# Kernel tuning notes

Hardware: AMD Instinct MI355X
Metric: run time of the kernel (lower is better)

The kernel has to match this reference:

```python
"""One inference step of a hybrid diffusion / flow-matching backbone (DEPTH trunk layers).

Every layer (same weights for context and latent tokens):
  macaron half-step SwiGLU FFN (residual weight 1/2)
  -> parallel head-group token mixing: ONE combined input projection whose columns are split into
     [S5 diagonal SSM (256 ch) | 2-D neighbourhood attention q,k,v (8 heads x 64) | spatial-gating MLP u,v (256 ch)],
     outputs concatenated into ONE output projection
  -> macaron half-step SwiGLU FFN.
Each sub-layer: pre-RMSNorm, adaLN shift/scale/gate from SiLU(cond) through a per-layer linear map
(cond = c for latent tokens, the learned constant c_ctx for context tokens).

Group (i) context pass: x_prompt (BATCH, SEQ, D_MODEL); context tokens read only context tokens.
Group (ii) denoising step: x_sample (DEC_BATCH, DEC_SEQ, D_MODEL), latent grid row = t // GRID_W,
col = t % GRID_W, conditioning c (DEC_BATCH, D_MODEL), cached context tensors of PAST_LEN tokens.

Cache / state inputs:
  cache_k, cache_v : (DEC_BATCH, DEPTH, PAST_LEN, NA_HEADS, NA_HEAD_DIM)  QK-normed context keys / values
  state_ssm        : (DEC_BATCH, DEPTH, 2, SSM_GROUPS, SSM_STATE, 2)  final context scan state
                     [direction (fwd, bwd), group, state index, (real, imag)]
Returns (y_prompt, y_sample, new_cache_k, new_cache_v, new_state_ssm):
  y_prompt      (BATCH, SEQ, D_MODEL)
  y_sample      (DEC_BATCH, DEC_SEQ, D_MODEL)
  new_cache_k   (BATCH, DEPTH, SEQ, NA_HEADS, NA_HEAD_DIM)
  new_cache_v   (BATCH, DEPTH, SEQ, NA_HEADS, NA_HEAD_DIM)
  new_state_ssm (BATCH, DEPTH, 2, SSM_GROUPS, SSM_STATE, 2)
"""
import math
import jax
import jax.numpy as jnp
from jax import lax
import numpy as np

D_MODEL = 1024
BATCH = 32
SEQ = 256
DEPTH = 2
DEC_BATCH = 4
DEC_SEQ = 4096
PAST_LEN = 256

GRID_W = 64
D_MIX = D_MODEL
SSM_WIDTH = D_MIX // 4
SSM_CH_PER_GROUP = 16
SSM_GROUPS = SSM_WIDTH // SSM_CH_PER_GROUP
SSM_STATE = 64
NA_WIDTH = D_MIX // 2
NA_HEAD_DIM = 64
NA_HEADS = NA_WIDTH // NA_HEAD_DIM
NA_MAX_ROWS = 8
NA_COLS = 16
GM_WIDTH = D_MIX - SSM_WIDTH - NA_WIDTH
GM_GROUPS = 4
GM_CHUNK = 128
D_FF = 2816
N_MOD = 9
IN_COLS = SSM_WIDTH + 3 * NA_WIDTH + 2 * GM_WIDTH
IN_SPLITS = (SSM_WIDTH, SSM_WIDTH + NA_WIDTH, SSM_WIDTH + 2 * NA_WIDTH, SSM_WIDTH + 3 * NA_WIDTH)
ATTN_Q_BLOCK = 128
RMS_EPS = 1e-6
LN_EPS = 1e-5
NEG_INF = -1e30


def rmsnorm(x, g):
    x32 = x.astype(jnp.float32)
    y = x32 * lax.rsqrt(jnp.mean(x32 * x32, axis=-1, keepdims=True) + RMS_EPS)
    return (y * g.astype(jnp.float32)).astype(x.dtype)


def layernorm(x):
    x32 = x.astype(jnp.float32)
    xc = x32 - jnp.mean(x32, axis=-1, keepdims=True)
    var = jnp.mean(xc * xc, axis=-1, keepdims=True)
    return (xc * lax.rsqrt(var + LN_EPS)).astype(x.dtype)


def modulate(h, shift, scale):
    return h * (1.0 + scale) + shift


def swiglu_ffn(h, w_in, w_out):
    gate, up = jnp.split(h @ w_in, 2, axis=-1)
    return (jax.nn.silu(gate) * up) @ w_out


def adaln(cond, w_ada, b_ada):
    mod = jax.nn.silu(cond) @ w_ada + b_ada
    return mod.reshape(cond.shape[0], N_MOD, D_MODEL)


def _linear_recurrence(e1, e2):
    a1, b1 = e1
    a2, b2 = e2
    return a1 * a2, a2 * b1 + b2


def ssm_mixer(x_ssm, lp, init_state):
    '''S5-style bidirectional diagonal SSM. x_ssm (B, L, SSM_WIDTH).
    init_state None (context: zero start, returns final states) or (B, 2, G, P, 2).'''
    f32 = jnp.float32
    b_, seq_len, _ = x_ssm.shape
    u = x_ssm.astype(f32).reshape(b_, seq_len, SSM_GROUPS, SSM_CH_PER_GROUP)
    uc = u.astype(jnp.complex64)
    y = lp['ssm_d'].astype(f32).reshape(SSM_GROUPS, SSM_CH_PER_GROUP) * u
    finals = []
    for d in range(2):
        reverse = d == 1
        lam = lax.complex(lp['ssm_lambda_re'][d].astype(f32), lp['ssm_lambda_im'][d].astype(f32))
        dt = jnp.exp(lp['ssm_log_dt'][d].astype(f32))[:, None]
        lbar = jnp.exp(lam * dt)
        b_mat = lax.complex(lp['ssm_b_re'][d].astype(f32), lp['ssm_b_im'][d].astype(f32))
        bbar = ((lbar - 1.0) / lam)[..., None] * b_mat
        c_mat = lax.complex(lp['ssm_c_re'][d].astype(f32), lp['ssm_c_im'][d].astype(f32))
        bu = jnp.einsum('gpc,blgc->blgp', bbar, uc)
        if init_state is not None:
            s0 = lax.complex(init_state[:, d, ..., 0].astype(f32), init_state[:, d, ..., 1].astype(f32))
            edge = seq_len - 1 if reverse else 0
            bu = bu.at[:, edge].add(lbar * s0)
        a = jnp.broadcast_to(lbar, bu.shape)
        _, s = lax.associative_scan(_linear_recurrence, (a, bu), axis=1, reverse=reverse)
        y = y + jnp.real(jnp.einsum('gcp,blgp->blgc', c_mat, s))
        if init_state is None:
            fin = s[:, 0] if reverse else s[:, seq_len - 1]
            finals.append(jnp.stack([jnp.real(fin), jnp.imag(fin)], axis=-1))
    y = jax.nn.gelu(y.reshape(b_, seq_len, SSM_WIDTH))
    y = y * jax.nn.sigmoid(y @ lp['ssm_glu_w'].astype(f32) + lp['ssm_glu_b'].astype(f32))
    final_state = jnp.stack(finals, axis=1) if init_state is None else None
    return y.astype(x_ssm.dtype), final_state


def dense_attention(q, k, v):
    '''Context-only softmax attention, 128-query blocks. q, k, v (B, S, H, Dh) -> (B, S, H*Dh).'''
    b_, s_len, h_, dh = q.shape
    nb = s_len // ATTN_Q_BLOCK
    qb = jnp.moveaxis(q.reshape(b_, nb, ATTN_Q_BLOCK, h_, dh), 1, 0)
    scale = dh ** -0.5

    def block(qi):
        s = jnp.einsum('bqhd,bkhd->bhqk', qi, k).astype(jnp.float32) * scale
        p = jax.nn.softmax(s, axis=-1).astype(v.dtype)
        return jnp.einsum('bhqk,bkhd->bqhd', p, v)

    out = lax.map(block, qb)
    return jnp.moveaxis(out, 0, 1).reshape(b_, s_len, h_ * dh)


def neighbourhood_attention(q, k, v, k_ctx, v_ctx, rpb):
    '''2-D neighbourhood attention over the latent grid plus all context keys in one softmax.
    q, k, v (B, L, H, Dh); k_ctx, v_ctx (B, P, H, Dh); rpb (H, 2*NA_MAX_ROWS-1, 2*NA_COLS-1).'''
    b_, seq_len, h_, dh = q.shape
    rows = seq_len // GRID_W
    kh = min(NA_MAX_ROWS, rows)
    kw = NA_COLS
    kb = 2 * kw
    nb = GRID_W // kw
    qcol = np.arange(GRID_W).reshape(nb, kw)
    kc0 = np.clip(np.arange(nb) * kw - kw // 2, 0, GRID_W - kb)
    kcol = kc0[:, None] + np.arange(kb)[None, :]
    cs = np.clip(qcol - kw // 2, 0, GRID_W - kw)
    win = (kcol[:, None, :] >= cs[:, :, None]) & (kcol[:, None, :] < cs[:, :, None] + kw)
    dc = np.clip(kcol[:, None, :] - qcol[:, :, None], -(kw - 1), kw - 1) + (kw - 1)
    bias_c = rpb[:, :, dc]
    q_g = q.reshape(b_, rows, GRID_W, h_, dh)
    k_g = k.reshape(b_, rows, GRID_W, h_, dh)
    v_g = v.reshape(b_, rows, GRID_W, h_, dh)
    scale = dh ** -0.5

    def row_block(r):
        rs = jnp.clip(r - kh // 2, 0, rows - kh)
        k_blk = lax.dynamic_slice_in_dim(k_g, rs, kh, axis=1)[:, :, kcol]
        v_blk = lax.dynamic_slice_in_dim(v_g, rs, kh, axis=1)[:, :, kcol]
        q_r = lax.dynamic_index_in_dim(q_g, r, axis=1, keepdims=False).reshape(b_, nb, kw, h_, dh)
        s_win = jnp.einsum('bnqhd,bknchd->bhnqkc', q_r, k_blk).astype(jnp.float32) * scale
        dr = rs + jnp.arange(kh) - r + (NA_MAX_ROWS - 1)
        bias = jnp.transpose(jnp.take(bias_c, dr, axis=1), (0, 2, 3, 1, 4))
        s_win = jnp.where(win[None, None, :, :, None, :], s_win + bias[None].astype(jnp.float32), NEG_INF)
        s_ctx = jnp.einsum('bnqhd,bkhd->bhnqk', q_r, k_ctx).astype(jnp.float32) * scale
        logits = jnp.concatenate([s_win.reshape(b_, h_, nb, kw, kh * kb), s_ctx], axis=-1)
        p = jax.nn.softmax(logits, axis=-1).astype(v.dtype)
        p_win = p[..., :kh * kb].reshape(b_, h_, nb, kw, kh, kb)
        p_ctx = p[..., kh * kb:]
        o = jnp.einsum('bhnqkc,bknchd->bnqhd', p_win, v_blk) + jnp.einsum('bhnqk,bkhd->bnqhd', p_ctx, v_ctx)
        return o.reshape(b_, GRID_W, h_, dh)

    out = lax.map(row_block, jnp.arange(rows))
    return jnp.moveaxis(out, 0, 1).reshape(b_, seq_len, h_ * dh)


def spatial_gating(uv, ws, bs):
    '''gMLP spatial gating on chunks of 128 positions. uv (B, L, 2*GM_WIDTH); ws (G, 128, 128); bs (G, 128).'''
    b_, seq_len, _ = uv.shape
    u, v = jnp.split(jax.nn.gelu(uv), 2, axis=-1)
    v = layernorm(v)
    vc = v.reshape(b_, seq_len // GM_CHUNK, GM_CHUNK, GM_GROUPS, GM_WIDTH // GM_GROUPS)
    sp = jnp.einsum('gij,bnjgc->bnigc', ws, vc) + jnp.transpose(bs)[:, :, None]
    return u * sp.reshape(b_, seq_len, GM_WIDTH)


def token_mixing(h, lp, ctx_kv, ssm_init):
    b_, seq_len, _ = h.shape
    x_ssm, q, k, v, uv = jnp.split(h @ lp['w_in'], IN_SPLITS, axis=-1)
    y_ssm, ssm_final = ssm_mixer(x_ssm, lp, ssm_init)
    q = rmsnorm(q.reshape(b_, seq_len, NA_HEADS, NA_HEAD_DIM), lp['na_q_norm'])
    k = rmsnorm(k.reshape(b_, seq_len, NA_HEADS, NA_HEAD_DIM), lp['na_k_norm'])
    v = v.reshape(b_, seq_len, NA_HEADS, NA_HEAD_DIM)
    if ctx_kv is None:
        y_na = dense_attention(q, k, v)
    else:
        y_na = neighbourhood_attention(q, k, v, ctx_kv[0], ctx_kv[1], lp['na_rpb'])
    y_gm = spatial_gating(uv, lp['gm_ws'], lp['gm_bs'])
    out = jnp.concatenate([y_ssm, y_na, y_gm], axis=-1) @ lp['w_out']
    ctx_state = (k, v, ssm_final) if ctx_kv is None else None
    return out, ctx_state


def trunk_layer(x, mod, lp, ctx_kv, ssm_init):
    mod = mod.astype(x.dtype)
    sh1, sc1, g1, sh2, sc2, g2, sh3, sc3, g3 = [mod[:, i][:, None, :] for i in range(N_MOD)]
    h = modulate(rmsnorm(x, lp['norm_ffn1']), sh1, sc1)
    x = x + 0.5 * g1 * swiglu_ffn(h, lp['ffn1_w_in'], lp['ffn1_w_out'])
    h = modulate(rmsnorm(x, lp['norm_mix']), sh2, sc2)
    mix, ctx_state = token_mixing(h, lp, ctx_kv, ssm_init)
    x = x + g2 * mix
    h = modulate(rmsnorm(x, lp['norm_ffn2']), sh3, sc3)
    x = x + 0.5 * g3 * swiglu_ffn(h, lp['ffn2_w_in'], lp['ffn2_w_out'])
    return x, ctx_state


def setup_inputs(seed: int = 0) -> dict:
    key = jax.random.key(seed)
    ks = jax.random.split(key, 40)
    f32 = jnp.float32

    def nrm(k, shape, scale):
        return jax.random.normal(k, shape, f32) * scale

    def gain(k, shape):
        return 1.0 + 0.01 * jax.random.normal(k, shape, f32)

    ssm_shape = (DEPTH, 2, SSM_GROUPS, SSM_STATE)
    n_idx = jnp.arange(SSM_STATE, dtype=f32)
    return {
        'x_prompt': nrm(ks[0], (BATCH, SEQ, D_MODEL), 1.0),
        'x_sample': nrm(ks[1], (DEC_BATCH, DEC_SEQ, D_MODEL), 1.0),
        'c': nrm(ks[2], (DEC_BATCH, D_MODEL), 1.0),
        'cache_k': nrm(ks[3], (DEC_BATCH, DEPTH, PAST_LEN, NA_HEADS, NA_HEAD_DIM), 1.0),
        'cache_v': nrm(ks[4], (DEC_BATCH, DEPTH, PAST_LEN, NA_HEADS, NA_HEAD_DIM), 1.0),
        'state_ssm': nrm(ks[5], (DEC_BATCH, DEPTH, 2, SSM_GROUPS, SSM_STATE, 2), 0.1),
        'c_ctx': nrm(ks[6], (D_MODEL,), 1.0),
        'w_ada': nrm(ks[7], (DEPTH, D_MODEL, N_MOD * D_MODEL), 0.02),
        'b_ada': nrm(ks[8], (DEPTH, N_MOD * D_MODEL), 0.02),
        'norm_ffn1': gain(ks[9], (DEPTH, D_MODEL)),
        'ffn1_w_in': nrm(ks[10], (DEPTH, D_MODEL, 2 * D_FF), D_MODEL ** -0.5),
        'ffn1_w_out': nrm(ks[11], (DEPTH, D_FF, D_MODEL), D_FF ** -0.5),
        'norm_mix': gain(ks[12], (DEPTH, D_MODEL)),
        'w_in': nrm(ks[13], (DEPTH, D_MODEL, IN_COLS), D_MODEL ** -0.5),
        'w_out': nrm(ks[14], (DEPTH, D_MIX, D_MODEL), D_MIX ** -0.5),
        'ssm_lambda_re': -0.5 + nrm(ks[15], ssm_shape, 0.01),
        'ssm_lambda_im': math.pi * n_idx + nrm(ks[16], ssm_shape, 0.01),
        'ssm_log_dt': jax.random.uniform(ks[17], (DEPTH, 2, SSM_GROUPS), f32, math.log(1e-3), math.log(1e-1)),
        'ssm_b_re': nrm(ks[18], (DEPTH, 2, SSM_GROUPS, SSM_STATE, SSM_CH_PER_GROUP), (2 * SSM_CH_PER_GROUP) ** -0.5),
        'ssm_b_im': nrm(ks[19], (DEPTH, 2, SSM_GROUPS, SSM_STATE, SSM_CH_PER_GROUP), (2 * SSM_CH_PER_GROUP) ** -0.5),
        'ssm_c_re': nrm(ks[20], (DEPTH, 2, SSM_GROUPS, SSM_CH_PER_GROUP, SSM_STATE), (2 * SSM_STATE) ** -0.5),
        'ssm_c_im': nrm(ks[21], (DEPTH, 2, SSM_GROUPS, SSM_CH_PER_GROUP, SSM_STATE), (2 * SSM_STATE) ** -0.5),
        'ssm_d': nrm(ks[22], (DEPTH, SSM_WIDTH), 1.0),
        'ssm_glu_w': nrm(ks[23], (DEPTH, SSM_WIDTH, SSM_WIDTH), SSM_WIDTH ** -0.5),
        'ssm_glu_b': nrm(ks[24], (DEPTH, SSM_WIDTH), 0.02),
        'na_q_norm': gain(ks[25], (DEPTH, NA_HEAD_DIM)),
        'na_k_norm': gain(ks[26], (DEPTH, NA_HEAD_DIM)),
        'na_rpb': nrm(ks[27], (DEPTH, NA_HEADS, 2 * NA_MAX_ROWS - 1, 2 * NA_COLS - 1), 0.1),
        'gm_ws': nrm(ks[28], (DEPTH, GM_GROUPS, GM_CHUNK, GM_CHUNK), GM_CHUNK ** -0.5),
        'gm_bs': gain(ks[29], (DEPTH, GM_GROUPS, GM_CHUNK)),
        'norm_ffn2': gain(ks[30], (DEPTH, D_MODEL)),
        'ffn2_w_in': nrm(ks[31], (DEPTH, D_MODEL, 2 * D_FF), D_MODEL ** -0.5),
        'ffn2_w_out': nrm(ks[32], (DEPTH, D_FF, D_MODEL), D_FF ** -0.5),
    }


def reference(x_prompt, x_sample, c, cache_k, cache_v, state_ssm, c_ctx, w_ada, b_ada,
              norm_ffn1, ffn1_w_in, ffn1_w_out, norm_mix, w_in, w_out,
              ssm_lambda_re, ssm_lambda_im, ssm_log_dt, ssm_b_re, ssm_b_im, ssm_c_re, ssm_c_im,
              ssm_d, ssm_glu_w, ssm_glu_b, na_q_norm, na_k_norm, na_rpb, gm_ws, gm_bs,
              norm_ffn2, ffn2_w_in, ffn2_w_out):
    stacked = {
        'norm_ffn1': norm_ffn1, 'ffn1_w_in': ffn1_w_in, 'ffn1_w_out': ffn1_w_out,
        'norm_mix': norm_mix, 'w_in': w_in, 'w_out': w_out,
        'ssm_lambda_re': ssm_lambda_re, 'ssm_lambda_im': ssm_lambda_im, 'ssm_log_dt': ssm_log_dt,
        'ssm_b_re': ssm_b_re, 'ssm_b_im': ssm_b_im, 'ssm_c_re': ssm_c_re, 'ssm_c_im': ssm_c_im,
        'ssm_d': ssm_d, 'ssm_glu_w': ssm_glu_w, 'ssm_glu_b': ssm_glu_b,
        'na_q_norm': na_q_norm, 'na_k_norm': na_k_norm, 'na_rpb': na_rpb,
        'gm_ws': gm_ws, 'gm_bs': gm_bs,
        'norm_ffn2': norm_ffn2, 'ffn2_w_in': ffn2_w_in, 'ffn2_w_out': ffn2_w_out,
    }
    xp = x_prompt
    xs = x_sample
    new_k, new_v, new_s = [], [], []
    for l in range(DEPTH):
        lp = {name: arr[l] for name, arr in stacked.items()}
        mod_ctx = adaln(c_ctx[None, :], w_ada[l], b_ada[l])
        xp, (k_c, v_c, s_c) = trunk_layer(xp, mod_ctx, lp, None, None)
        new_k.append(k_c)
        new_v.append(v_c)
        new_s.append(s_c)
        mod_lat = adaln(c, w_ada[l], b_ada[l])
        xs, _ = trunk_layer(xs, mod_lat, lp, (cache_k[:, l], cache_v[:, l]), state_ssm[:, l])
    new_cache_k = jnp.stack(new_k, axis=1)
    new_cache_v = jnp.stack(new_v, axis=1)
    new_state_ssm = jnp.stack(new_s, axis=1)
    return (xp, xs, new_cache_k, new_cache_v, new_state_ssm)
```

## Files before the change

### kernel.hip

```cpp
#include <hip/hip_runtime.h>
#include <hip/hip_cooperative_groups.h>
#include <cstdio>
#include <cstdint>

typedef unsigned short bf16_t;
namespace {
constexpr int D = 1024, BATCH = 32, SEQ = 256, DEPTH = 2, DB = 4, DSEQ = 4096, PAST = 256;
constexpr int GW = 64, SSMW = 256, NAW = 512, NH = 8, HD = 64, GMW = 256, FF = 2816, NMOD = 9, INC = 2304;
constexpr int SG = 16, SC = 16, SP = 64;
constexpr int MC = BATCH * SEQ, ML = DB * DSEQ, MT = MC + ML;
constexpr size_t MiB = 1u << 20;
constexpr size_t WS_CTL = 0, WS_MOD = 1 * MiB, WS_SSMP = 2 * MiB, WS_CK = 3 * MiB, WS_CVT = 5 * MiB, WS_E = 7 * MiB;
constexpr size_t WS_WSB = 13 * MiB, WS_GLT = 13 * MiB + MiB / 2;
constexpr size_t WS_BMF = 14 * MiB, WS_CFF = 14 * MiB + MiB / 2;
constexpr size_t WS_SHW = MiB + 384 * 1024, WS_ROWSS = 15 * MiB, WS_WN = 15 * MiB + 768 * 1024;
constexpr int SHW_LAYER = 5 * (2 * 2 * FF + INC), SHW_J1 = 5 * 2 * FF, SHW_J2 = 5 * (2 * FF + INC);
constexpr size_t WS_W = 16 * MiB, WS_H = 96 * MiB, WS_ACT = 144 * MiB;
constexpr size_t WS_XSSM = 144 * MiB, WS_Q = 168 * MiB, WS_K = 192 * MiB, WS_VT = 216 * MiB, WS_U = 240 * MiB, WS_VG = 252 * MiB;
constexpr size_t WS_SIN = 264 * MiB, WS_MIX = 276 * MiB, WS_XH2B = 324 * MiB, WS_END = 332 * MiB;
constexpr size_t XH_OUT_OFF = 48 * MiB; constexpr int XH2_SPLIT_PM = 80;
constexpr size_t O_YP = 0, O_YS = (size_t)MC * D, O_CK = (size_t)MT * D, O_CV = O_CK + (size_t)BATCH * DEPTH * SEQ * NAW,
                 O_ST = O_CV + (size_t)BATCH * DEPTH * SEQ * NAW;

__device__ __forceinline__ float bf2f(bf16_t v) { return __uint_as_float(((unsigned)v) << 16); }
__device__ __forceinline__ bf16_t f2bf(float f) { unsigned u = __float_as_uint(f); return (bf16_t)((u + 0x7fffu + ((u >> 16) & 1u)) >> 16); }
__device__ __forceinline__ float silu_f(float x) { return x / (1.f + __expf(-x)); }
__device__ __forceinline__ float gelu_tanh(float x) { const float u = 0.7978845608028654f * (x + 0.044715f * x * x * x); return 0.5f * x * (1.f + tanhf(u)); }
__device__ __forceinline__ int modrow(int m) { return m < MC ? 0 : 1 + (m - MC) / DSEQ; }
__device__ __forceinline__ float wave_sum(float v) {
#pragma unroll
    for (int o = 1; o < 64; o <<= 1) v += __shfl_xor(v, o);
    return v;
}

struct Params {
    const float* in[33];
    float* out;
    unsigned char* ws;
    int ph_lo, ph_hi, rep_mask, pad;
};


template <int OFF> __device__ __forceinline__ unsigned long long karg64() {
    unsigned long long v;
    asm volatile("s_load_dwordx2 %0, %1, %2\n\ts_waitcnt lgkmcnt(0)" : "=s"(v) : "s"(__builtin_amdgcn_kernarg_segment_ptr()), "i"(OFF) : "memory");
    return v;
}
__device__ __forceinline__ int tid_opaque() { int t = threadIdx.x; asm volatile("" : "+v"(t)); return t; }
#define GASP __attribute__((address_space(1)))
#define PIN(i) ((const float*)(const GASP float*)karg64<8 * (i)>())
#define POUT ((float*)(GASP float*)karg64<8 * 33>())
#define PWS ((unsigned char*)(GASP unsigned char*)karg64<8 * 34>())
constexpr int NWAVES = 8, LDS_BYTES = 147456, LDS_CTL_OFF = LDS_BYTES - 64, CW_BAR = 4096, CW_PASSA = 1024, CW_PASSA_TOP = 3200;
constexpr size_t WL_STRIDE = 40 * MiB, WO_W1A = 0, WO_W2A = 11 * MiB, WO_WIN = 16 * MiB + MiB / 2, WO_WOUT = 21 * MiB, WO_W1B = 23 * MiB, WO_W2B = 34 * MiB;
enum { PH_PRO = 0, PH_X0 = 1, PH_F1IN = 2, PH_F1OUT, PH_WIN, PH_MIX1, PH_MIX2, PH_WOUT, PH_F2IN, PH_F2OUT, PH_PER_LAYER = 8 };
constexpr int NPHASES = 2 + DEPTH * PH_PER_LAYER;
constexpr int PROBE_REP_MASK = 0;


namespace pg8 {
#define PG8_LAS __attribute__((address_space(3)))
typedef unsigned short bf16_t;
typedef short bf16x8 __attribute__((ext_vector_type(8)));
typedef float f32x4 __attribute__((ext_vector_type(4)));
typedef unsigned u32x4 __attribute__((ext_vector_type(4)));
constexpr int BM = 256, BK = 64, HALF = 128, HTB = HALF * BK * 2  , STAGE_BYTES = 8 * HTB, NXCD = 8, WGM = 8;

__host__ __device__ __forceinline__ int lds_byte(int r, int c) { const int st = (r >> 4) * 2 + (c >> 5), rr = r & 15, cc = c & 31, ob = rr * 64 + cc * 2; return st * 1024 + (ob ^ (((ob >> 9) & 1) << 5)); }
__host__ __device__ __forceinline__ void stage_rc(int b, int& R, int& C) { const int st = b / 1024, sb = b % 1024, swz = sb ^ (((sb >> 9) & 1) << 5); R = (st >> 1) * 16 + swz / 64; C = (st & 1) * 32 + (swz % 64) / 2; }
__host__ __device__ __forceinline__ int perm32(int rho) { const int n = rho >> 4, i = rho & 15; return 8 * (i >> 2) + 4 * n + (i & 3); }

struct Unit { int pm, pn, mask; };
struct Gemm { const bf16_t* A; const bf16_t* Bt; int M, N, K; };

struct StaticOrder {
    int nM, nN, nwg, G, c;
    __host__ __device__ void init(int M, int N, int G_, int c_) { nM = M / BM; nN = N / BM; nwg = nM * nN; G = G_; c = c_; }
    __host__ __device__ bool next(int i, Unit& u) const {
        const int rfull = nwg / G, left = nwg - rfull * G;
        long L = (long)i * G + c; u.mask = 3;
        if (i == rfull && left > 0 && 2 * left <= G) { if (c >= 2 * left) return false; L = (long)i * G + (c >> 1); u.mask = 1 << (c & 1); }
        if (L >= nwg) return false;
        int wgid = (int)L; { const int q = nwg / NXCD, r = nwg % NXCD, xcd = wgid % NXCD, off = wgid / NXCD; wgid = (xcd < r ? xcd * (q + 1) : r * (q + 1) + (xcd - r) * q) + off; }
        const int nig = WGM * nN, gid = wgid / nig, fm = gid * WGM, gsz = (nM - fm) < WGM ? (nM - fm) : WGM;
        u.pm = fm + ((wgid % nig) % gsz); u.pn = (wgid % nig) / gsz; return true;
    }
    __device__ __forceinline__ void a_ready(const Unit&) const {}
    __device__ __forceinline__ void done(const Unit&) const {}
};
__device__ __forceinline__ unsigned cvt_pk_bf16(float lo, float hi) { unsigned r; asm volatile("v_cvt_pk_bf16_f32 %0, %1, %2" : "=v"(r) : "v"(lo), "v"(hi)); return r; }

__device__ __forceinline__ float silu_fast(float x) { return x * __builtin_amdgcn_rcpf(1.f + __builtin_amdgcn_exp2f(-1.4426950408889634f * x)); }
__device__ __forceinline__ float gelu_fast(float x) {
    const float u2 = 1.5957691216057308f * (x + 0.044715f * x * x * x);
    return x * __builtin_amdgcn_rcpf(1.f + __builtin_amdgcn_exp2f(-1.4426950408889634f * u2));
}
struct EpiFfnIn {
    static constexpr bool PERM = true, AFTER_DRAIN = false;
    int l, second;
    __device__ __forceinline__ void operator()(const f32x4 (&acc)[2][2][4][2], const Unit& u, int wr, int wc, int fr, int fq) const {
        asm volatile("" : "+v"(fr), "+v"(fq));
        unsigned char* ws = PWS; bf16_t* ACT = (bf16_t*)(ws + WS_ACT);
        const float* rowss = (const float*)(ws + WS_ROWSS) + (size_t)(l * 3 + (second ? 2 : 0)) * MT; const float* shw = (const float*)(ws + WS_SHW) + (size_t)l * SHW_LAYER + (second ? SHW_J2 : 0);
        const int row0 = u.pm * 256 + wr * 64 + fr, col0 = u.pn * 128 + wc * 32 + 8 * fq;
        const float* sp = shw + (size_t)modrow(u.pm * 256) * (2 * FF) + u.pn * 256 + wc * 32 + 8 * fq;
        const f32x4 sg0 = *(const f32x4*)sp, sg1 = *(const f32x4*)(sp + 4), su0 = *(const f32x4*)(sp + 128), su1 = *(const f32x4*)(sp + 132);
#pragma unroll
        for (int ai = 0; ai < 2; ++ai) if ((u.mask >> ai) & 1)
#pragma unroll
            for (int m = 0; m < 4; ++m) {
                const int row = row0 + ai * 128 + m * 16;
                const float ri = rsqrtf(rowss[row] * (1.f / D) + 1e-6f);
                const f32x4 g0 = acc[ai][0][m][0] * ri + sg0, g1 = acc[ai][0][m][1] * ri + sg1, u0 = acc[ai][1][m][0] * ri + su0, u1 = acc[ai][1][m][1] * ri + su1;
                u32x4 w;
                w.x = cvt_pk_bf16(silu_fast(g0[0]) * u0[0], silu_fast(g0[1]) * u0[1]); w.y = cvt_pk_bf16(silu_fast(g0[2]) * u0[2], silu_fast(g0[3]) * u0[3]);
                w.z = cvt_pk_bf16(silu_fast(g1[0]) * u1[0], silu_fast(g1[1]) * u1[1]); w.w = cvt_pk_bf16(silu_fast(g1[2]) * u1[2], silu_fast(g1[3]) * u1[3]);
                *(u32x4*)(ACT + (size_t)row * FF + col0) = w;
            }
    }
};
typedef _Float16 f16x8 __attribute__((ext_vector_type(8)));
typedef _Float16 f16x4 __attribute__((ext_vector_type(4)));
typedef float f32x8 __attribute__((ext_vector_type(8)));
struct EpiRes {
    static constexpr bool PERM = true, AFTER_DRAIN = false;
    int l, kind;
    __device__ __forceinline__ void operator()(const f32x4 (&acc)[2][2][4][2], const Unit& u, int wr, int wc, int fr, int fq) const {
        asm volatile("" : "+v"(fr), "+v"(fq));
        unsigned char* ws = PWS; float* X = POUT;
        const int step = l * 3 + kind;
        const bool out_f32 = step == DEPTH * 3 - 1;
        const GASP unsigned char* rp; GASP unsigned char* wp;
        if (out_f32) rp = (const GASP unsigned char*)(u.pm < XH2_SPLIT_PM ? ws + WS_W : ws + WS_XH2B - (size_t)XH2_SPLIT_PM * 256 * D * 2);
        else rp = (const GASP unsigned char*)X + XH_OUT_OFF;
        if (out_f32) wp = (GASP unsigned char*)X;
        else if (step == DEPTH * 3 - 2) wp = (GASP unsigned char*)(u.pm < XH2_SPLIT_PM ? ws + WS_W : ws + WS_XH2B - (size_t)XH2_SPLIT_PM * 256 * D * 2);
        else wp = (GASP unsigned char*)X + XH_OUT_OFF;
        const int row0 = u.pm * 256 + wr * 64 + fr, mr = modrow(u.pm * 256);
        const float fac = kind == 1 ? 1.f : 0.5f;
        const float* gate = (const float*)(ws + WS_MOD) + ((size_t)l * 5 + mr) * NMOD * D + (kind == 0 ? 2 : kind == 1 ? 5 : 8) * D;
        const int nl = kind == 2 ? l + 1 : l, nn = nl * 3 + (kind == 0 ? 1 : kind == 1 ? 2 : 0);
        const bool wn = nl < DEPTH;
        bf16_t* H = (bf16_t*)(ws + WS_H); const float* wnp = (const float*)(ws + WS_WN) + ((size_t)nn * 5 + mr) * D; float* rowss_next = (float*)(ws + WS_ROWSS) + (size_t)nn * MT;
        f32x4 ga[2], gb[2], wa[2], wb[2];
#pragma unroll
        for (int bj = 0; bj < 2; ++bj) {
            const int col = u.pn * 256 + bj * 128 + wc * 32 + 8 * fq;
            ga[bj] = *(const f32x4*)(gate + col) * fac; gb[bj] = *(const f32x4*)(gate + col + 4) * fac;
            wa[bj] = (f32x4){0.f, 0.f, 0.f, 0.f}; wb[bj] = wa[bj];
            if (wn) { wa[bj] = *(const f32x4*)(wnp + col); wb[bj] = *(const f32x4*)(wnp + col + 4); }
        }
#pragma unroll
        for (int ai = 0; ai < 2; ++ai) if ((u.mask >> ai) & 1)
#pragma unroll
            for (int m = 0; m < 4; ++m) {
                const int row = row0 + ai * 128 + m * 16;
                float ssq = 0.f;
#pragma unroll
                for (int bj = 0; bj < 2; ++bj) {
                    const size_t ro = (size_t)row * D + u.pn * 256 + bj * 128 + wc * 32 + 8 * fq;
                    f32x4 x0, x1;
                    { const f32x8 fv = __builtin_convertvector(*(const GASP f16x8*)((const GASP _Float16*)rp + ro), f32x8); x0 = fv.lo; x1 = fv.hi; }
                    x0 += ga[bj] * acc[ai][bj][m][0]; x1 += gb[bj] * acc[ai][bj][m][1];
                    if (out_f32) { GASP float* x = (GASP float*)wp + ro; *(GASP f32x4*)x = x0; *(GASP f32x4*)(x + 4) = x1; }
                    else { f32x8 fv; fv.lo = x0; fv.hi = x1; *(GASP f16x8*)((GASP _Float16*)wp + ro) = __builtin_convertvector(fv, f16x8); }
                    if (wn) {
                        ssq += ((x0[0] * x0[0] + x0[1] * x0[1]) + (x0[2] * x0[2] + x0[3] * x0[3])) + ((x1[0] * x1[0] + x1[1] * x1[1]) + (x1[2] * x1[2] + x1[3] * x1[3]));
                        const f32x4 h0 = x0 * wa[bj], h1 = x1 * wb[bj];
                        u32x4 w; w.x = cvt_pk_bf16(h0[0], h0[1]); w.y = cvt_pk_bf16(h0[2], h0[3]); w.z = cvt_pk_bf16(h1[0], h1[1]); w.w = cvt_pk_bf16(h1[2], h1[3]);
                        *(u32x4*)(H + ro) = w;
                    }
                }
                if (wn) { ssq += __shfl_xor(ssq, 16); ssq += __shfl_xor(ssq, 32); if (fq == 0) (void)__hip_atomic_fetch_add(rowss_next + row, ssq, __ATOMIC_RELAXED, __HIP_MEMORY_SCOPE_AGENT); }
            }
    }
};
struct EpiWin {
    static constexpr bool PERM = true, AFTER_DRAIN = false;
    int l;
    __device__ __forceinline__ void operator()(f32x4 (&acc)[2][2][4][2], const Unit& u, int wr, int wc, int fr, int fq) const {
        asm volatile("" : "+v"(fr), "+v"(fq));
        unsigned char* ws = PWS; float* out = POUT; const float* qn = PIN(25) + l * HD; const float* kn = PIN(26) + l * HD;
        const float* rowss = (const float*)(ws + WS_ROWSS) + (size_t)(l * 3 + 1) * MT; const float* shw = (const float*)(ws + WS_SHW) + (size_t)l * SHW_LAYER + SHW_J1;
        const int row0 = u.pm * 256 + wr * 64 + fr, pn = u.pn;
        {
            const float* sp = shw + (size_t)modrow(u.pm * 256) * INC + pn * 256 + wc * 32 + 8 * fq;
            f32x4 sv[2][2];
#pragma unroll
            for (int bj = 0; bj < 2; ++bj) { sv[bj][0] = *(const f32x4*)(sp + bj * 128); sv[bj][1] = *(const f32x4*)(sp + bj * 128 + 4); }
#pragma unroll
            for (int ai = 0; ai < 2; ++ai) if ((u.mask >> ai) & 1)
#pragma unroll
                for (int m = 0; m < 4; ++m) {
                    const float ri = rsqrtf(rowss[row0 + ai * 128 + m * 16] * (1.f / D) + 1e-6f);
#pragma unroll
                    for (int bj = 0; bj < 2; ++bj) { acc[ai][bj][m][0] = acc[ai][bj][m][0] * ri + sv[bj][0]; acc[ai][bj][m][1] = acc[ai][bj][m][1] * ri + sv[bj][1]; }
                }
        }
        float* XS = (float*)(ws + WS_XSSM); bf16_t* Q = (bf16_t*)(ws + WS_Q); bf16_t* K = (bf16_t*)(ws + WS_K); bf16_t* VT = (bf16_t*)(ws + WS_VT); bf16_t* U = (bf16_t*)(ws + WS_U); bf16_t* VG = (bf16_t*)(ws + WS_VG);
        float* ock = out + O_CK; float* ocv = out + O_CV;
        if (pn == 0) {
#pragma unroll
            for (int ai = 0; ai < 2; ++ai) if ((u.mask >> ai) & 1)
#pragma unroll
                for (int m = 0; m < 4; ++m)
#pragma unroll
                    for (int bj = 0; bj < 2; ++bj) { float* o = XS + (size_t)(row0 + ai * 128 + m * 16) * SSMW + bj * 128 + wc * 32 + 8 * fq;
                        *(f32x4*)o = acc[ai][bj][m][0]; *(f32x4*)(o + 4) = acc[ai][bj][m][1]; }
        } else if (pn <= 4) {
            const bool isk = pn >= 3; const int h = 4 * ((pn - 1) & 1) + wc;
            const float* gn = isk ? kn : qn; bf16_t* O = isk ? K : Q;
            f32x4 gv[2][2];
#pragma unroll
            for (int bj = 0; bj < 2; ++bj)
#pragma unroll
                for (int n = 0; n < 2; ++n) gv[bj][n] = *(const f32x4*)(gn + 32 * bj + 8 * fq + 4 * n);
#pragma unroll
            for (int ai = 0; ai < 2; ++ai) if ((u.mask >> ai) & 1)
#pragma unroll
                for (int m = 0; m < 4; ++m) {
                    float ss = 0.f;
#pragma unroll
                    for (int bj = 0; bj < 2; ++bj)
#pragma unroll
                        for (int n = 0; n < 2; ++n) { const f32x4 v = acc[ai][bj][m][n]; ss += (v[0] * v[0] + v[1] * v[1]) + (v[2] * v[2] + v[3] * v[3]); }
                    ss += __shfl_xor(ss, 16); ss += __shfl_xor(ss, 32);
                    const float rinv = rsqrtf(ss * (1.f / HD) + 1e-6f);
                    const int row = row0 + ai * 128 + m * 16;
#pragma unroll
                    for (int bj = 0; bj < 2; ++bj) {
                        const f32x4 v0 = acc[ai][bj][m][0] * rinv * gv[bj][0], v1 = acc[ai][bj][m][1] * rinv * gv[bj][1];
                        u32x4 w; w.x = cvt_pk_bf16(v0[0], v0[1]); w.y = cvt_pk_bf16(v0[2], v0[3]); w.z = cvt_pk_bf16(v1[0], v1[1]); w.w = cvt_pk_bf16(v1[2], v1[3]);
                        const int d = 32 * bj + 8 * fq;
                        *(u32x4*)(O + (size_t)row * NAW + h * HD + d) = w;
                        if (isk && u.pm < MC / 256) { const int b = row / SEQ, t = row % SEQ; float* o = ock + ((((size_t)b * DEPTH + l) * SEQ + t) * NH + h) * HD + d;
                            *(f32x4*)o = v0; *(f32x4*)(o + 4) = v1; }
                    }
                }
        } else if (pn <= 6) {
            const bool ctx = u.pm < MC / 256;
#pragma unroll
            for (int ai = 0; ai < 2; ++ai) if ((u.mask >> ai) & 1)
#pragma unroll
                for (int m = 0; m < 4; ++m) {
                    const int row = row0 + ai * 128 + m * 16;
                    size_t vb; int Lq; float* oc = nullptr;
                    if (ctx) { const int b = row / SEQ, t = row % SEQ; vb = (size_t)b * NH * HD * SEQ + t; Lq = SEQ; oc = ocv + (((size_t)b * DEPTH + l) * SEQ + t) * NAW; }
                    else { const int r2 = row - MC, b = r2 / DSEQ, t = r2 % DSEQ; vb = (size_t)MC * NAW + (size_t)b * NH * HD * DSEQ + t; Lq = DSEQ; }
#pragma unroll
                    for (int bj = 0; bj < 2; ++bj) {
                        const int cl = (pn - 5) * 256 + bj * 128 + wc * 32 + 8 * fq;
                        const f32x4 v0 = acc[ai][bj][m][0], v1 = acc[ai][bj][m][1];
                        bf16_t* o = VT + vb + (size_t)cl * Lq;
                        o[0] = f2bf(v0[0]); o[(size_t)Lq] = f2bf(v0[1]); o[(size_t)2 * Lq] = f2bf(v0[2]); o[(size_t)3 * Lq] = f2bf(v0[3]);
                        o[(size_t)4 * Lq] = f2bf(v1[0]); o[(size_t)5 * Lq] = f2bf(v1[1]); o[(size_t)6 * Lq] = f2bf(v1[2]); o[(size_t)7 * Lq] = f2bf(v1[3]);
                        if (ctx) { *(f32x4*)(oc + cl) = v0; *(f32x4*)(oc + cl + 4) = v1; }
                    }
                }
        } else {
            bf16_t* O = pn == 7 ? U : VG;
#pragma unroll
            for (int ai = 0; ai < 2; ++ai) if ((u.mask >> ai) & 1)
#pragma unroll
                for (int m = 0; m < 4; ++m)
#pragma unroll
                    for (int bj = 0; bj < 2; ++bj) {
                        const f32x4 v0 = acc[ai][bj][m][0], v1 = acc[ai][bj][m][1];
                        u32x4 w; w.x = cvt_pk_bf16(gelu_fast(v0[0]), gelu_fast(v0[1])); w.y = cvt_pk_bf16(gelu_fast(v0[2]), gelu_fast(v0[3]));
                        w.z = cvt_pk_bf16(gelu_fast(v1[0]), gelu_fast(v1[1])); w.w = cvt_pk_bf16(gelu_fast(v1[2]), gelu_fast(v1[3]));
                        *(u32x4*)(O + (size_t)(row0 + ai * 128 + m * 16) * GMW + bj * 128 + wc * 32 + 8 * fq) = w;
                    }
        }
    }
};

template <class Epi, class Sched, bool ALIGN_EPI = false, bool SP2 = false>
__device__ __forceinline__ void gemm_phase(PG8_LAS unsigned char* lds, const Gemm g, const Sched& S, const Epi& E) {
    const int tid = tid_opaque(), wid = __builtin_amdgcn_readfirstlane(tid >> 6), lane = tid & 63, wr = wid >> 2, wc = wid & 3, fr = lane & 15, fq = lane >> 4;
    const int K = g.K, nt = K / BK;
    unsigned voffA[2], voffB[2];
#pragma unroll
    for (int i = 0; i < 2; ++i) { int R, C; stage_rc(tid * 16 + i * 8192, R, C); const int Rb = Epi::PERM ? ((R & ~31) + perm32(R & 31)) : R;
        voffA[i] = (unsigned)(R * K + C) * 2u; voffB[i] = (unsigned)(Rb * K + C) * 2u; }
    const size_t kstep = (size_t)(BK * 2);
    const size_t hstep = (size_t)HALF * K * 2;
    const size_t tstep = 2 * hstep;
    const unsigned ldsw = (unsigned)wid * 1024u;
    const int aoff = lds_byte(wr * 64 + fr, fq * 8), boff = lds_byte(wc * 32 + fr, fq * 8);
#define PG8_SA(b, h) (((b) * 2 + (h)) * HTB)
#define PG8_SB(b, h) ((4 + (b) * 2 + (h)) * HTB)
#define PG8_STAGE(bufoff, gbase, voff) do { _Pragma("unroll") for (int _i = 0; _i < 2; ++_i) \
        __builtin_amdgcn_global_load_lds((const unsigned*)((const char*)(gbase) + (voff)[_i]), (PG8_LAS unsigned*)(lds + (bufoff) + ldsw + _i * 8192), 16, 0, 0); } while (0)
#define PG8_LDA(dst, b, h) do { _Pragma("unroll") for (int m = 0; m < 4; ++m) _Pragma("unroll") for (int k = 0; k < 2; ++k) dst[m][k] = *(const PG8_LAS bf16x8*)(lds + PG8_SA(b, h) + aoff + m * 2048 + k * 1024); } while (0)
#define PG8_LDB(dst, b, h) do { _Pragma("unroll") for (int n = 0; n < 2; ++n) _Pragma("unroll") for (int k = 0; k < 2; ++k) dst[n][k] = *(const PG8_LAS bf16x8*)(lds + PG8_SB(b, h) + boff + n * 2048 + k * 1024); } while (0)
#define PG8_MMA(ai, bj, At, Bt) do { __builtin_amdgcn_s_setprio(1); _Pragma("unroll") for (int m = 0; m < 4; ++m) _Pragma("unroll") for (int n = 0; n < 2; ++n) _Pragma("unroll") for (int k = 0; k < 2; ++k) \
        acc[ai][bj][m][n] = __builtin_amdgcn_mfma_f32_16x16x32_bf16(Bt[n][k], At[m][k], acc[ai][bj][m][n], 0, 0, 0); __builtin_amdgcn_s_setprio(0); } while (0)
#define PG8_WAIT_V(n) asm volatile("s_waitcnt vmcnt(" #n ")" ::: "memory")
#define PG8_WAIT_L(n) asm volatile("s_waitcnt lgkmcnt(" #n ")" ::: "memory")
#define PG8_BAR __builtin_amdgcn_s_barrier()
#define PG8_SCHED __builtin_amdgcn_sched_barrier(0)
    Unit cur, nxt; int ui = 0;
    if (!S.next(0, cur)) return;
    f32x4 acc[2][2][4][2];
#pragma unroll
    for (int a = 0; a < 2; ++a)
#pragma unroll
        for (int b = 0; b < 2; ++b)
#pragma unroll
            for (int m = 0; m < 4; ++m)
#pragma unroll
                for (int n = 0; n < 2; ++n) acc[a][b][m][n] = (f32x4){0.f, 0.f, 0.f, 0.f};
    bf16x8 At[4][2], B0[2][2], B1[2][2];
    const char* cA = (const char*)g.A + (size_t)cur.pm * tstep; const char* cB = (const char*)g.Bt + (size_t)cur.pn * tstep;
    S.a_ready(cur);
    if constexpr (SP2) {
        PG8_STAGE(PG8_SB(0, 0), cB, voffB); PG8_STAGE(PG8_SB(0, 1), cB + hstep, voffB); PG8_STAGE(PG8_SA(0, 0), cA, voffA); PG8_STAGE(PG8_SA(0, 1), cA + hstep, voffA);
        if (wr == 1) PG8_BAR;
        PG8_WAIT_V(2); PG8_BAR;
        PG8_STAGE(PG8_SB(1, 0), cB + kstep, voffB); PG8_STAGE(PG8_SA(1, 0), cA + kstep, voffA); PG8_STAGE(PG8_SB(1, 1), cB + hstep + kstep, voffB);
        PG8_WAIT_V(6); PG8_BAR;
    } else {
        PG8_STAGE(PG8_SB(0, 0), cB, voffB); PG8_STAGE(PG8_SA(0, 0), cA, voffA); PG8_STAGE(PG8_SB(0, 1), cB + hstep, voffB); PG8_STAGE(PG8_SA(0, 1), cA + hstep, voffA);
        if (wr == 1) PG8_BAR;
        PG8_WAIT_V(4); PG8_BAR;
        PG8_STAGE(PG8_SB(1, 0), cB + kstep, voffB); PG8_STAGE(PG8_SA(1, 0), cA + kstep, voffA); PG8_STAGE(PG8_SB(1, 1), cB + hstep + kstep, voffB);
        PG8_WAIT_V(6); PG8_BAR;
    }
    for (;;) {
        const bool has_next = S.next(ui + 1, nxt);
        const char* nA = has_next ? (const char*)g.A + (size_t)nxt.pm * tstep : cA; const char* nB = has_next ? (const char*)g.Bt + (size_t)nxt.pn * tstep : cB;
        for (int t = 0; t < nt; t += 2) {
            const bool last = (t == nt - 2);
            const char* a1 = cA + (size_t)(t + 1) * kstep;
            const char* a2 = last ? nA : cA + (size_t)(t + 2) * kstep; const char* b2 = last ? nB : cB + (size_t)(t + 2) * kstep;
            const char* a3 = a2 + kstep; const char* b3 = b2 + kstep;
            if (last && has_next) S.a_ready(nxt);
            if constexpr (SP2) {
            PG8_LDB(B0, 0, 0); PG8_LDB(B1, 0, 1); PG8_SCHED; if (cur.mask & 1) PG8_LDA(At, 0, 0); PG8_STAGE(PG8_SA(1, 1), a1 + hstep, voffA);
            PG8_WAIT_V(8); PG8_WAIT_L(0); PG8_BAR; if (cur.mask & 1) { PG8_MMA(0, 0, At, B0); PG8_MMA(0, 1, At, B1); } PG8_BAR; PG8_SCHED;
            if (cur.mask & 2) PG8_LDA(At, 0, 1); PG8_STAGE(PG8_SB(0, 0), b2, voffB); PG8_STAGE(PG8_SB(0, 1), b2 + hstep, voffB); PG8_STAGE(PG8_SA(0, 0), a2, voffA);
            PG8_WAIT_V(8); PG8_WAIT_L(0); PG8_BAR; if (cur.mask & 2) { PG8_MMA(1, 0, At, B0); PG8_MMA(1, 1, At, B1); } PG8_BAR; PG8_SCHED;
            PG8_LDB(B0, 1, 0); PG8_LDB(B1, 1, 1); PG8_SCHED; if (cur.mask & 1) PG8_LDA(At, 1, 0); PG8_STAGE(PG8_SA(0, 1), a2 + hstep, voffA);
            PG8_WAIT_V(8); PG8_WAIT_L(0); PG8_BAR; if (cur.mask & 1) { PG8_MMA(0, 0, At, B0); PG8_MMA(0, 1, At, B1); } PG8_BAR; PG8_SCHED;
            if (cur.mask & 2) PG8_LDA(At, 1, 1); PG8_STAGE(PG8_SB(1, 0), b3, voffB); PG8_STAGE(PG8_SB(1, 1), b3 + hstep, voffB); PG8_STAGE(PG8_SA(1, 0), a3, voffA);
            PG8_WAIT_V(8); PG8_WAIT_L(0); PG8_BAR; if (cur.mask & 2) { PG8_MMA(1, 0, At, B0); PG8_MMA(1, 1, At, B1); } PG8_BAR; PG8_SCHED;
            } else {
            PG8_LDB(B0, 0, 0); PG8_SCHED; PG8_LDA(At, 0, 0); PG8_STAGE(PG8_SA(1, 1), a1 + hstep, voffA);
            PG8_WAIT_L(8); PG8_BAR; PG8_WAIT_L(0); PG8_MMA(0, 0, At, B0); PG8_BAR; PG8_SCHED;
            PG8_LDB(B1, 0, 1); PG8_STAGE(PG8_SB(0, 0), b2, voffB);
            PG8_BAR; PG8_WAIT_L(0); PG8_MMA(0, 1, At, B1); PG8_BAR;
            PG8_LDA(At, 0, 1); PG8_STAGE(PG8_SA(0, 0), a2, voffA);
            PG8_BAR; PG8_WAIT_L(0); PG8_MMA(1, 0, At, B0); PG8_BAR; PG8_SCHED;
            PG8_STAGE(PG8_SB(0, 1), b2 + hstep, voffB);
            PG8_WAIT_V(6); PG8_BAR; PG8_MMA(1, 1, At, B1); PG8_BAR;
            PG8_LDB(B0, 1, 0); PG8_SCHED; PG8_LDA(At, 1, 0); PG8_STAGE(PG8_SA(0, 1), a2 + hstep, voffA);
            PG8_WAIT_L(8); PG8_BAR; PG8_WAIT_L(0); PG8_MMA(0, 0, At, B0); PG8_BAR; PG8_SCHED;
            PG8_LDB(B1, 1, 1); PG8_STAGE(PG8_SB(1, 0), b3, voffB);
            PG8_BAR; PG8_WAIT_L(0); PG8_MMA(0, 1, At, B1); PG8_BAR;
            PG8_LDA(At, 1, 1); PG8_STAGE(PG8_SA(1, 0), a3, voffA);
            PG8_BAR; PG8_WAIT_L(0); PG8_MMA(1, 0, At, B0); PG8_BAR; PG8_SCHED;
            PG8_STAGE(PG8_SB(1, 1), b3 + hstep, voffB);
            PG8_WAIT_V(6); PG8_BAR; PG8_MMA(1, 1, At, B1); PG8_BAR;
            }
        }
        if constexpr (ALIGN_EPI) { if (wr == 0) PG8_BAR; }
        if constexpr (!Epi::AFTER_DRAIN) { E(acc, cur, wr, wc, fr, fq); S.done(cur); }
        if (!has_next) break;
#pragma unroll
        for (int a = 0; a < 2; ++a)
#pragma unroll
            for (int b = 0; b < 2; ++b)
#pragma unroll
                for (int m = 0; m < 4; ++m)
#pragma unroll
                    for (int n = 0; n < 2; ++n) acc[a][b][m][n] = (f32x4){0.f, 0.f, 0.f, 0.f};
        cur = nxt; cA = nA; cB = nB; ++ui;
        if constexpr (ALIGN_EPI) { if (wr == 1) PG8_BAR; }
    }
    PG8_WAIT_V(0);
    if constexpr (!ALIGN_EPI) { if (wr == 0) PG8_BAR; }
    PG8_BAR;
    if constexpr (Epi::AFTER_DRAIN) { E.fused(acc, cur, wr, wc, fr, fq, lds, wid, lane); S.done(cur); }
#undef PG8_SA
#undef PG8_SB
#undef PG8_STAGE
#undef PG8_LDA
#undef PG8_LDB
#undef PG8_MMA
#undef PG8_WAIT_V
#undef PG8_WAIT_L
#undef PG8_BAR
#undef PG8_SCHED
}

}

#define LAS __attribute__((address_space(3)))

__device__ __forceinline__ void transpose_item(const float* W, int K, int N, bf16_t* WT, int k0, int ns0, int nd0, LAS float* scr, int lane) {
    float v[32];
    const float* wp = W + (size_t)(k0 + (lane >> 5)) * N + ns0 + (lane & 31);
#pragma unroll
    for (int i = 0; i < 32; ++i) v[i] = wp[(size_t)(2 * i) * N];
#pragma unroll
    for (int i = 0; i < 32; ++i) scr[(2 * i + (lane >> 5)) * 33 + (lane & 31)] = v[i];
    asm volatile("s_waitcnt lgkmcnt(0)" ::: "memory");
    const int c = lane & 7;
#pragma unroll
    for (int j = 0; j < 4; ++j) { const int n = (lane >> 3) + 8 * j; const LAS float* s = scr + (8 * c) * 33 + n;
        pg8::u32x4 o; o.x = pg8::cvt_pk_bf16(s[0 * 33], s[1 * 33]); o.y = pg8::cvt_pk_bf16(s[2 * 33], s[3 * 33]); o.z = pg8::cvt_pk_bf16(s[4 * 33], s[5 * 33]); o.w = pg8::cvt_pk_bf16(s[6 * 33], s[7 * 33]);
        *(pg8::u32x4*)(WT + (size_t)(nd0 + n) * K + k0 + 8 * c) = o; }
    asm volatile("s_waitcnt lgkmcnt(0)" ::: "memory");
}
__device__ __forceinline__ void prologue_phase(LAS unsigned char* lds, int vcu, int G) {
    const int tid = tid_opaque(), lane = tid & 63, wave = __builtin_amdgcn_readfirstlane(tid >> 6);
    {
        LAS float* sc = (LAS float*)lds;
        LAS float* red = (LAS float*)(lds + 20480);
        const float* cctx = PIN(6); const float* cc = PIN(2);
        for (int i = tid; i < 5 * D; i += NWAVES * 64) { const int r = i / D, k = i % D; const float v = r == 0 ? cctx[k] : cc[(r - 1) * D + k]; sc[i] = v / (1.f + __expf(-v)); }
        __syncthreads();
        constexpr int KQ = 16, NBLK = NMOD * D / 128, NIT = DEPTH * NBLK * KQ;
        int it0 = (int)((long)vcu * NIT / G); const int it1 = (int)((long)(vcu + 1) * NIT / G);
        while (it0 < it1) {
            const int blk = it0 / KQ, ke = it1 < (blk + 1) * KQ ? it1 : (blk + 1) * KQ, nk = ke - it0;
            const int l = blk / NBLK, n0 = (blk % NBLK) * 128, kbeg = (it0 % KQ) * (D / KQ);
            const float* w = PIN(7) + (size_t)l * D * NMOD * D + n0 + (lane & 31) * 4;
            const int kb = kbeg + wave * (nk * 8) + (lane >> 5), nl = nk * 4;
            pg8::f32x4 a[5];
#pragma unroll
            for (int r = 0; r < 5; ++r) a[r] = (pg8::f32x4){0.f, 0.f, 0.f, 0.f};
#pragma unroll 1
            for (int i0 = 0; i0 < nl; i0 += 12) {
                pg8::f32x4 wv[12];
#pragma unroll
                for (int i = 0; i < 12; ++i) { const int ii = i0 + i < nl ? i0 + i : nl - 1; wv[i] = *(const pg8::f32x4*)(w + (size_t)(kb + 2 * ii) * NMOD * D); }
#pragma unroll
                for (int i = 0; i < 12; ++i) { const bool ok = i0 + i < nl; const int k = kb + 2 * (ok ? i0 + i : nl - 1);
#pragma unroll
                    for (int r = 0; r < 5; ++r) a[r] += wv[i] * (ok ? sc[r * D + k] : 0.f); }
            }
#pragma unroll
            for (int r = 0; r < 5; ++r) {
#pragma unroll
                for (int e = 0; e < 4; ++e) a[r][e] += __shfl_xor(a[r][e], 32);
                if (lane < 32) *(LAS pg8::f32x4*)(red + (wave * 5 + r) * 128 + lane * 4) = a[r]; }
            __syncthreads();
            const float* bada = PIN(8); float* modo = (float*)(PWS + WS_MOD);
            for (int o = tid; o < 5 * 128; o += NWAVES * 64) { const int r = o / 128, c = o % 128; float s = kbeg == 0 ? bada[l * NMOD * D + n0 + c] : 0.f;
#pragma unroll
                for (int w8 = 0; w8 < 8; ++w8) s += red[(w8 * 5 + r) * 128 + c];
                (void)__hip_atomic_fetch_add(modo + ((size_t)l * 5 + r) * NMOD * D + n0 + c, s, __ATOMIC_RELAXED, __HIP_MEMORY_SCOPE_AGENT); }
            __syncthreads();
            it0 = ke;
        }
        __syncthreads();
    }
    {
        LAS float* scr = (LAS float*)(lds + wave * 16384);
        const int gw = vcu * NWAVES + wave, NGW = G * NWAVES;
        constexpr int I_FIN = (D / 64) * (2 * FF / 32), I_FOUT = (FF / 64) * (D / 32), I_WIN = (D / 64) * (INC / 32), I_WOUT = (D / 64) * (D / 32);
        constexpr int I_LAYER = 2 * I_FIN + 2 * I_FOUT + I_WIN + I_WOUT;
        for (int it = gw; it < DEPTH * I_LAYER; it += NGW) {
            const int l = it / I_LAYER; int r = it % I_LAYER;
            unsigned char* wl = PWS + WS_W + (size_t)l * WL_STRIDE;
            int which = 0;
            if (r >= I_FIN) { r -= I_FIN; which = 1; if (r >= I_FOUT) { r -= I_FOUT; which = 2; if (r >= I_WIN) { r -= I_WIN; which = 3; if (r >= I_WOUT) { r -= I_WOUT; which = 4; if (r >= I_FIN) { r -= I_FIN; which = 5; } } } } }
            if (which == 0 || which == 4) {
                const float* W = (which == 0 ? PIN(10) : PIN(31)) + (size_t)l * D * 2 * FF; bf16_t* WT = (bf16_t*)(wl + (which == 0 ? WO_W1A : WO_W1B));
                const int nblk = 2 * FF / 32, kb = r / nblk, nd0 = (r % nblk) * 32; const int pn = nd0 / 256, c = nd0 % 256, bj = c / 128, x = c % 128;
                transpose_item(W, D, 2 * FF, WT, kb * 64, bj * FF + 128 * pn + x, nd0, scr, lane);
            } else if (which == 1 || which == 5) {
                const float* W = (which == 1 ? PIN(11) : PIN(32)) + (size_t)l * FF * D; bf16_t* WT = (bf16_t*)(wl + (which == 1 ? WO_W2A : WO_W2B));
                const int nblk = D / 32, kb = r / nblk, nd0 = (r % nblk) * 32;
                transpose_item(W, FF, D, WT, kb * 64, nd0, nd0, scr, lane);
            } else if (which == 2) {
                const float* W = PIN(13) + (size_t)l * D * INC; bf16_t* WT = (bf16_t*)(wl + WO_WIN);
                const int nblk = INC / 32, kb = r / nblk, nd0 = (r % nblk) * 32; const int pn = nd0 / 256, c = nd0 % 256;
                int ns0 = nd0; if (pn >= 1 && pn <= 4) { const int bj = c / 128, wc = (c % 128) / 32; ns0 = 256 * pn + 64 * wc + 32 * bj; }
                transpose_item(W, D, INC, WT, kb * 64, ns0, nd0, scr, lane);
            } else {
                const float* W = PIN(14) + (size_t)l * D * D; bf16_t* WT = (bf16_t*)(wl + WO_WOUT);
                const int nblk = D / 32, kb = r / nblk, nd0 = (r % nblk) * 32;
                transpose_item(W, D, D, WT, kb * 64, nd0, nd0, scr, lane);
            }
        }
    }
    const int gt = vcu * (NWAVES * 64) + tid, NGT = G * NWAVES * 64;
    const int gtr = (G - 1 - vcu) * (NWAVES * 64) + tid;
    {
        constexpr int NSLOT = DEPTH * 4 * 128 * 128, CTOT = DB * DEPTH * PAST * NH * HD;
        static_assert(DEPTH * SSMW * SSMW == NSLOT && CTOT == 8 * NSLOT && DEPTH * 3 * MT <= 2 * NSLOT, "slot loop layout");
        const float* gws = PIN(28); bf16_t* wsb = (bf16_t*)(PWS + WS_WSB); const float* glw = PIN(23); bf16_t* glt = (bf16_t*)(PWS + WS_GLT); float* rs = (float*)(PWS + WS_ROWSS);
        const float* cki = PIN(3); const float* cvi = PIN(4); bf16_t* cko = (bf16_t*)(PWS + WS_CK); bf16_t* cvo = (bf16_t*)(PWS + WS_CVT);
        for (int sl = gt; sl < NSLOT; sl += NGT) {
            const float w0 = gws[sl];
            const int gk = sl % SSMW, gn = (sl / SSMW) % SSMW, gl = sl / (SSMW * SSMW);
            const float g0 = glw[((size_t)gl * SSMW + gk) * SSMW + gn];
            float kv[8], vv[8];
#pragma unroll
            for (int j = 0; j < 8; ++j) { kv[j] = cki[sl + j * NSLOT]; vv[j] = cvi[sl + j * NSLOT]; }
            wsb[sl] = f2bf(w0); glt[sl] = f2bf(g0);
            rs[sl] = 0.f; if (sl + NSLOT < DEPTH * 3 * MT) rs[sl + NSLOT] = 0.f;
#pragma unroll
            for (int j = 0; j < 8; ++j) { const int idx = sl + j * NSLOT;
                const int d = idx % HD, h = (idx / HD) % NH, t = (idx / (HD * NH)) % PAST, l = (idx / (HD * NH * PAST)) % DEPTH, b = idx / (HD * NH * PAST * DEPTH);
                cko[((((size_t)l * DB + b) * NH + h) * PAST + t) * HD + d] = f2bf(kv[j]);
                cvo[((((size_t)l * DB + b) * NH + h) * HD + d) * PAST + t] = f2bf(vv[j]); }
        }
    }
    for (int idx = gtr; idx < DEPTH * 2 * SG * SP; idx += NGT) {
        const int g = (idx / SP) % SG, ld = idx / (SP * SG);
        const float lre = PIN(15)[idx], lim = PIN(16)[idx];
        const float dt = expf(PIN(17)[ld * SG + g]);
        const float er = expf(lre * dt); float sn, cs; sincosf(lim * dt, &sn, &cs);
        const float br = er * cs, bi = er * sn;
        const float nr = br - 1.f, ni = bi, den = lre * lre + lim * lim;
        const float cr = (nr * lre + ni * lim) / den, ci = (ni * lre - nr * lim) / den;
        float2* lb = (float2*)(PWS + WS_SSMP); float2* bb = (float2*)(PWS + WS_SSMP + 64 * 1024);
        lb[idx] = make_float2(br, bi);
        const float* bre = PIN(18); const float* bim = PIN(19);
        float bxr[SC], bxi[SC];
#pragma unroll
        for (int c = 0; c < SC; ++c) { const float xr = bre[(size_t)idx * SC + c], xi = bim[(size_t)idx * SC + c];
            bxr[c] = cr * xr - ci * xi; bxi[c] = cr * xi + ci * xr; bb[(size_t)idx * SC + c] = make_float2(bxr[c], bxi[c]); }
        const int pp = idx % SP; pg8::u32x4* bmf = (pg8::u32x4*)(PWS + WS_BMF) + ((size_t)(idx / SP) * 8 + pp / 8) * 64;
#pragma unroll
        for (int part = 0; part < 2; ++part)
#pragma unroll
            for (int q4 = 0; q4 < 4; ++q4) { const int c0 = 8 * (q4 & 1); pg8::u32x4 w;
                w.x = pg8::cvt_pk_bf16(part ? bxi[c0 + 0] : bxr[c0 + 0], part ? bxi[c0 + 1] : bxr[c0 + 1]); w.y = pg8::cvt_pk_bf16(part ? bxi[c0 + 2] : bxr[c0 + 2], part ? bxi[c0 + 3] : bxr[c0 + 3]);
                w.z = pg8::cvt_pk_bf16(part ? bxi[c0 + 4] : bxr[c0 + 4], part ? bxi[c0 + 5] : bxr[c0 + 5]); w.w = pg8::cvt_pk_bf16(part ? bxi[c0 + 6] : bxr[c0 + 6], part ? bxi[c0 + 7] : bxr[c0 + 7]);
                bmf[16 * q4 + 2 * (pp % 8) + part] = w; }
    }
    {
        const float* cre0 = PIN(20); const float* cim0 = PIN(21); pg8::u32x4* cff = (pg8::u32x4*)(PWS + WS_CFF);
        for (int idx = gtr; idx < DEPTH * 2 * SG * 4 * 64; idx += NGT) {
            const int ln = idx & 63, ks = (idx >> 6) & 3, ldg = idx >> 8, rr = ln & 15, qq = ln >> 4;
            const float* a = cre0 + ((size_t)ldg * SC + rr) * SP + 16 * ks + 4 * qq; const float* b = cim0 + ((size_t)ldg * SC + rr) * SP + 16 * ks + 4 * qq;
            pg8::u32x4 w; w.x = pg8::cvt_pk_bf16(a[0], -b[0]); w.y = pg8::cvt_pk_bf16(a[1], -b[1]); w.z = pg8::cvt_pk_bf16(a[2], -b[2]); w.w = pg8::cvt_pk_bf16(a[3], -b[3]);
            cff[idx] = w;
        }
    }
}
__device__ __forceinline__ void x0_phase(int vcu, int G) {
    const int tid = tid_opaque(), lane = tid & 63, wave = __builtin_amdgcn_readfirstlane(tid >> 6);
    const int gw = vcu * NWAVES + wave, NGW = G * NWAVES;
    const float* modb = (const float*)(PWS + WS_MOD);
    {
        const float* gain = PIN(9); const float* xp = PIN(0); const float* xs = PIN(1); bf16_t* Hb = (bf16_t*)(PWS + WS_H); float* rs = (float*)(PWS + WS_ROWSS);
        for (int row = gw; row < MT; row += NGW) {
            const float* src = row < MC ? xp + (size_t)row * D : xs + (size_t)(row - MC) * D;
            const float* sc = modb + (size_t)modrow(row) * NMOD * D + 1 * D;
            float4 v[4]; float ss = 0.f;
#pragma unroll
            for (int j = 0; j < 4; ++j) { v[j] = ((const float4*)src)[lane + 64 * j]; ss += v[j].x * v[j].x + v[j].y * v[j].y + v[j].z * v[j].z + v[j].w * v[j].w; }
            ss = wave_sum(ss);
            if (lane == 0) rs[row] = ss;
            bf16_t* Hr = Hb + (size_t)row * D; _Float16* Xr = (_Float16*)((unsigned char*)POUT + XH_OUT_OFF) + (size_t)row * D;
#pragma unroll
            for (int j = 0; j < 4; ++j) {
                const int c0 = (lane + 64 * j) * 4;
                { pg8::f32x4 xv; xv[0] = v[j].x; xv[1] = v[j].y; xv[2] = v[j].z; xv[3] = v[j].w; *(pg8::f16x4*)(Xr + c0) = __builtin_convertvector(xv, pg8::f16x4); }
                const float4 g4 = *(const float4*)(gain + c0), s4 = *(const float4*)(sc + c0);
                uint2 o;
                o.x = pg8::cvt_pk_bf16(v[j].x * g4.x * (1.f + s4.x), v[j].y * g4.y * (1.f + s4.y));
                o.y = pg8::cvt_pk_bf16(v[j].z * g4.z * (1.f + s4.z), v[j].w * g4.w * (1.f + s4.w));
                *(uint2*)(Hr + c0) = o;
            }
        }
    }
    {
        float* wn = (float*)(PWS + WS_WN);
        const int gt = vcu * (NWAVES * 64) + tid, NGT = G * NWAVES * 64;
        for (int idx = gt; idx < DEPTH * 3 * 5 * D; idx += NGT) {
            const int c = idx % D, mr = (idx / D) % 5, j = (idx / (5 * D)) % 3, l = idx / (15 * D);
            const float g = (j == 0 ? PIN(9) : j == 1 ? PIN(12) : PIN(30))[l * D + c];
            wn[idx] = g * (1.f + modb[((size_t)l * 5 + mr) * NMOD * D + (3 * j + 1) * D + c]);
        }
    }
    {
        float* shw = (float*)(PWS + WS_SHW);
        constexpr int TPL = (2 * 2 * FF + INC) / 16;
        const int r = lane & 15, q4 = lane >> 4;
        for (int it = gw; it < DEPTH * TPL; it += NGW) {
            const int l = it / TPL, t = it % TPL;
            int j, n0, N; size_t wo;
            if (t < 2 * FF / 16) { j = 0; n0 = t * 16; wo = WO_W1A; N = 2 * FF; } else if (t < (2 * FF + INC) / 16) { j = 1; n0 = (t - 2 * FF / 16) * 16; wo = WO_WIN; N = INC; } else { j = 2; n0 = (t - (2 * FF + INC) / 16) * 16; wo = WO_W1B; N = 2 * FF; }
            const bf16_t* wt = (const bf16_t*)(PWS + WS_W + (size_t)l * WL_STRIDE + wo) + (size_t)(n0 + r) * D + 8 * q4;
            const float* sh = modb + ((size_t)l * 5 + (r < 5 ? r : 4)) * NMOD * D + (3 * j) * D + 8 * q4;
            const bool valid = r < 5;
            pg8::f32x4 ah = (pg8::f32x4){0.f, 0.f, 0.f, 0.f}, al = ah;
#pragma unroll 4
            for (int ks = 0; ks < 32; ++ks) {
                const pg8::bf16x8 b = *(const pg8::bf16x8*)(wt + 32 * ks);
                const pg8::f32x4 s0 = *(const pg8::f32x4*)(sh + 32 * ks), s1 = *(const pg8::f32x4*)(sh + 32 * ks + 4);
                const float sv[8] = {s0[0], s0[1], s0[2], s0[3], s1[0], s1[1], s1[2], s1[3]};
                unsigned hw[4], lw[4];
#pragma unroll
                for (int i = 0; i < 4; ++i) { const unsigned hp = pg8::cvt_pk_bf16(sv[2 * i], sv[2 * i + 1]);
                    const unsigned lp = pg8::cvt_pk_bf16(sv[2 * i] - __uint_as_float(hp << 16), sv[2 * i + 1] - __uint_as_float(hp & 0xffff0000u));
                    hw[i] = valid ? hp : 0u; lw[i] = valid ? lp : 0u; }
                pg8::u32x4 hv, lv; hv.x = hw[0]; hv.y = hw[1]; hv.z = hw[2]; hv.w = hw[3]; lv.x = lw[0]; lv.y = lw[1]; lv.z = lw[2]; lv.w = lw[3];
                ah = __builtin_amdgcn_mfma_f32_16x16x32_bf16(__builtin_bit_cast(pg8::bf16x8, hv), b, ah, 0, 0, 0);
                al = __builtin_amdgcn_mfma_f32_16x16x32_bf16(__builtin_bit_cast(pg8::bf16x8, lv), b, al, 0, 0, 0);
            }
            const pg8::f32x4 sum = ah + al;
            float* o = shw + (size_t)l * SHW_LAYER + (j == 0 ? 0 : j == 1 ? SHW_J1 : SHW_J2) + n0 + r;
            if (q4 == 0) { o[0] = sum[0]; o[(size_t)N] = sum[1]; o[(size_t)2 * N] = sum[2]; o[(size_t)3 * N] = sum[3]; }
            else if (q4 == 1) o[(size_t)4 * N] = sum[0];
        }
    }
}
typedef short bf16x8 __attribute__((ext_vector_type(8)));
typedef float f32x4 __attribute__((ext_vector_type(4)));
typedef unsigned u32x4 __attribute__((ext_vector_type(4)));
typedef float f32x2 __attribute__((ext_vector_type(2)));
typedef unsigned u32x2 __attribute__((ext_vector_type(2)));
constexpr float QK_SCALE_LOG2E = 0.125f * 1.4426950408889634f;
constexpr int AK_STRIDE = 72, AV_STRIDE = 264, ATT_V_OFF = 256 * AK_STRIDE * 2, ATT_B_OFF = ATT_V_OFF + 64 * AV_STRIDE * 2;
__device__ __forceinline__ bf16x8 ldg8(const bf16_t* p) { return *(const bf16x8*)p; }
__device__ __forceinline__ void softmax_pv_step(const f32x4 sa, const f32x4 sb, float& m, float& lsum, f32x4 (&o)[4], const bf16x8 (&vf)[4]) {
    const float mx8 = fmaxf(fmaxf(fmaxf(sa[0], sa[1]), fmaxf(sa[2], sa[3])), fmaxf(fmaxf(sb[0], sb[1]), fmaxf(sb[2], sb[3])));
    if (__builtin_amdgcn_ballot_w64(mx8 > m + 8.f) != 0ull) {
        float mx = fmaxf(mx8, __shfl_xor(mx8, 16)); mx = fmaxf(mx, __shfl_xor(mx, 32));
        const float mn = fmaxf(m, mx), alpha = __builtin_amdgcn_exp2f(m - mn); m = mn; lsum *= alpha;
#pragma unroll
        for (int dt = 0; dt < 4; ++dt) o[dt] = o[dt] * alpha;
    }
    float p[8];
#pragma unroll
    for (int i = 0; i < 4; ++i) { p[i] = __builtin_amdgcn_exp2f(sa[i] - m); p[4 + i] = __builtin_amdgcn_exp2f(sb[i] - m); }
    lsum += ((p[0] + p[1]) + (p[2] + p[3])) + ((p[4] + p[5]) + (p[6] + p[7]));
    u32x4 pw; pw.x = pg8::cvt_pk_bf16(p[0], p[1]); pw.y = pg8::cvt_pk_bf16(p[2], p[3]); pw.z = pg8::cvt_pk_bf16(p[4], p[5]); pw.w = pg8::cvt_pk_bf16(p[6], p[7]);
    const bf16x8 pf = __builtin_bit_cast(bf16x8, pw);
#pragma unroll
    for (int dt = 0; dt < 4; ++dt) o[dt] = __builtin_amdgcn_mfma_f32_16x16x32_bf16(vf[dt], pf, o[dt], 0, 0, 0);
}
__device__ __forceinline__ void softmax_pv_step2(const f32x4 sa, const f32x4 sb, float& m, float& lsum, f32x4 (&o)[4], const bf16x8 (&vf)[4],
                                                 const f32x4 ta, const f32x4 tb, float& m2, float& l2, f32x4 (&o2)[4], const bf16x8 (&vf2)[4]) {
    const float mx8 = fmaxf(fmaxf(fmaxf(sa[0], sa[1]), fmaxf(sa[2], sa[3])), fmaxf(fmaxf(sb[0], sb[1]), fmaxf(sb[2], sb[3])));
    const float nx8 = fmaxf(fmaxf(fmaxf(ta[0], ta[1]), fmaxf(ta[2], ta[3])), fmaxf(fmaxf(tb[0], tb[1]), fmaxf(tb[2], tb[3])));
    if (__builtin_amdgcn_ballot_w64(mx8 > m + 8.f || nx8 > m2 + 8.f) != 0ull) {
        float mx = fmaxf(mx8, __shfl_xor(mx8, 16)); mx = fmaxf(mx, __shfl_xor(mx, 32));
        float nx = fmaxf(nx8, __shfl_xor(nx8, 16)); nx = fmaxf(nx, __shfl_xor(nx, 32));
        const float mn = fmaxf(m, mx), alpha = __builtin_amdgcn_exp2f(m - mn); m = mn; lsum *= alpha;
        const float nn = fmaxf(m2, nx), beta = __builtin_amdgcn_exp2f(m2 - nn); m2 = nn; l2 *= beta;
#pragma unroll
        for (int dt = 0; dt < 4; ++dt) { o[dt] = o[dt] * alpha; o2[dt] = o2[dt] * beta; }
    }
    float p[8], q[8];
#pragma unroll
    for (int i = 0; i < 4; ++i) { p[i] = __builtin_amdgcn_exp2f(sa[i] - m); p[4 + i] = __builtin_amdgcn_exp2f(sb[i] - m); q[i] = __builtin_amdgcn_exp2f(ta[i] - m2); q[4 + i] = __builtin_amdgcn_exp2f(tb[i] - m2); }
    lsum += ((p[0] + p[1]) + (p[2] + p[3])) + ((p[4] + p[5]) + (p[6] + p[7]));
    l2 += ((q[0] + q[1]) + (q[2] + q[3])) + ((q[4] + q[5]) + (q[6] + q[7]));
    u32x4 pw; pw.x = pg8::cvt_pk_bf16(p[0], p[1]); pw.y = pg8::cvt_pk_bf16(p[2], p[3]); pw.z = pg8::cvt_pk_bf16(p[4], p[5]); pw.w = pg8::cvt_pk_bf16(p[6], p[7]);
    u32x4 qw; qw.x = pg8::cvt_pk_bf16(q[0], q[1]); qw.y = pg8::cvt_pk_bf16(q[2], q[3]); qw.z = pg8::cvt_pk_bf16(q[4], q[5]); qw.w = pg8::cvt_pk_bf16(q[6], q[7]);
    const bf16x8 pf = __builtin_bit_cast(bf16x8, pw), qf = __builtin_bit_cast(bf16x8, qw);
#pragma unroll
    for (int dt = 0; dt < 4; ++dt) { o[dt] = __builtin_amdgcn_mfma_f32_16x16x32_bf16(vf[dt], pf, o[dt], 0, 0, 0); o2[dt] = __builtin_amdgcn_mfma_f32_16x16x32_bf16(vf2[dt], qf, o2[dt], 0, 0, 0); }
}
__device__ __forceinline__ void qk_tiles(const bf16x8 a0, const bf16x8 a1, const bf16x8 b0, const bf16x8 b1, const bf16x8 (&qf)[2], f32x4& sa, f32x4& sb) {
    sa = (f32x4){0.f, 0.f, 0.f, 0.f}; sb = (f32x4){0.f, 0.f, 0.f, 0.f};
    sa = __builtin_amdgcn_mfma_f32_16x16x32_bf16(a0, qf[0], sa, 0, 0, 0); sa = __builtin_amdgcn_mfma_f32_16x16x32_bf16(a1, qf[1], sa, 0, 0, 0);
    sb = __builtin_amdgcn_mfma_f32_16x16x32_bf16(b0, qf[0], sb, 0, 0, 0); sb = __builtin_amdgcn_mfma_f32_16x16x32_bf16(b1, qf[1], sb, 0, 0, 0);
}
__device__ __forceinline__ void attn_stage_kv(LAS unsigned char* lds, const bf16_t* ksrc, int krs, const bf16_t* vsrc, int tid) {
    LAS bf16_t* kl = (LAS bf16_t*)lds; LAS bf16_t* vl = (LAS bf16_t*)(lds + ATT_V_OFF);
#pragma unroll
    for (int i = 0; i < 4; ++i) { const int c = tid + NWAVES * 64 * i, row = c >> 3, part = c & 7;
        *(LAS bf16x8*)(kl + row * AK_STRIDE + part * 8) = ldg8(ksrc + (size_t)row * krs + part * 8); }
#pragma unroll
    for (int i = 0; i < 4; ++i) { const int c = tid + NWAVES * 64 * i, d = c >> 5, part = c & 31;
        *(LAS bf16x8*)(vl + d * AV_STRIDE + part * 8) = ldg8(vsrc + (size_t)d * 256 + part * 8); }
}
__device__ __forceinline__ void attn_lds_logits(const LAS unsigned char* lds, int k0, const bf16x8 (&qf)[2], f32x4& sa, f32x4& sb, bf16x8 (&vf)[4], int r, int q4) {
    const LAS bf16_t* ka = (const LAS bf16_t*)lds + (k0 + 8 * (r >> 2) + (r & 3)) * AK_STRIDE + 8 * q4;
    const LAS bf16_t* vl = (const LAS bf16_t*)(lds + ATT_V_OFF) + r * AV_STRIDE + 8 * q4 + k0;
    const bf16x8 a0 = *(const LAS bf16x8*)ka, a1 = *(const LAS bf16x8*)(ka + 32), b0 = *(const LAS bf16x8*)(ka + 4 * AK_STRIDE), b1 = *(const LAS bf16x8*)(ka + 4 * AK_STRIDE + 32);
#pragma unroll
    for (int dt = 0; dt < 4; ++dt) vf[dt] = *(const LAS bf16x8*)(vl + dt * 16 * AV_STRIDE);
    qk_tiles(a0, a1, b0, b1, qf, sa, sb);
    sa = sa * QK_SCALE_LOG2E; sb = sb * QK_SCALE_LOG2E;
}
__device__ __forceinline__ void attn_lds_block(const LAS unsigned char* lds, int k0, const bf16x8 (&qf)[2], float& m, float& lsum, f32x4 (&o)[4], int r, int q4) {
    const LAS bf16_t* ka = (const LAS bf16_t*)lds + (k0 + 8 * (r >> 2) + (r & 3)) * AK_STRIDE + 8 * q4;
    const LAS bf16_t* vl = (const LAS bf16_t*)(lds + ATT_V_OFF) + r * AV_STRIDE + 8 * q4 + k0;
    const bf16x8 a0 = *(const LAS bf16x8*)ka, a1 = *(const LAS bf16x8*)(ka + 32), b0 = *(const LAS bf16x8*)(ka + 4 * AK_STRIDE), b1 = *(const LAS bf16x8*)(ka + 4 * AK_STRIDE + 32);
    bf16x8 vf[4];
#pragma unroll
    for (int dt = 0; dt < 4; ++dt) vf[dt] = *(const LAS bf16x8*)(vl + dt * 16 * AV_STRIDE);
    f32x4 sa, sb; qk_tiles(a0, a1, b0, b1, qf, sa, sb);
    sa = sa * QK_SCALE_LOG2E; sb = sb * QK_SCALE_LOG2E;
    softmax_pv_step(sa, sb, m, lsum, o, vf);
}
__device__ __forceinline__ void attn_merge(float& m, float& lsum, f32x4 (&o)[4], const float m2, const float l2, const f32x4 (&o2)[4]) {
    const float mn = fmaxf(m, m2), fa = __builtin_amdgcn_exp2f(m - mn), fb = __builtin_amdgcn_exp2f(m2 - mn);
    m = mn; lsum = lsum * fa + l2 * fb;
#pragma unroll
    for (int dt = 0; dt < 4; ++dt) o[dt] = o[dt] * fa + o2[dt] * fb;
}
__device__ __forceinline__ void attn_store(bf16_t* orow, float lsum, const f32x4 (&o)[4]) {
    lsum += __shfl_xor(lsum, 16); lsum += __shfl_xor(lsum, 32);
    const float inv = 1.f / lsum;
#pragma unroll
    for (int dt = 0; dt < 4; ++dt) { uint2 w; w.x = pg8::cvt_pk_bf16(o[dt][0] * inv, o[dt][1] * inv); w.y = pg8::cvt_pk_bf16(o[dt][2] * inv, o[dt][3] * inv); *(uint2*)(orow + 16 * dt) = w; }
}
__device__ __forceinline__ void attn_ctx_phase(LAS unsigned char* lds, int vcu, int G) {
    const int tid = tid_opaque(), lane = tid & 63, wave = __builtin_amdgcn_readfirstlane(tid >> 6), r = lane & 15, q4 = lane >> 4;
    const bf16_t* Q = (const bf16_t*)(PWS + WS_Q); const bf16_t* K = (const bf16_t*)(PWS + WS_K); const bf16_t* VT = (const bf16_t*)(PWS + WS_VT);
    bf16_t* MIX = (bf16_t*)(PWS + WS_MIX);
    for (int it = vcu; it < BATCH * NH; it += G) {
        const int h = it % NH, b = it / NH;
        __syncthreads();
        attn_stage_kv(lds, K + (size_t)b * SEQ * NAW + h * HD, NAW, VT + (size_t)(b * NH + h) * HD * SEQ, tid);
        __syncthreads();
#pragma unroll 1
        for (int task = wave; task < SEQ / 16; task += NWAVES) {
            const size_t rowq = (size_t)b * SEQ + task * 16 + r;
            bf16x8 qf[2];
            qf[0] = ldg8(Q + rowq * NAW + h * HD + 8 * q4); qf[1] = ldg8(Q + rowq * NAW + h * HD + 32 + 8 * q4);
            f32x4 o[4]; float m = -1e30f, lsum = 0.f;
#pragma unroll
            for (int dt = 0; dt < 4; ++dt) o[dt] = (f32x4){0.f, 0.f, 0.f, 0.f};
            f32x4 o2[4]; float m2 = -1e30f, l2 = 0.f;
#pragma unroll
            for (int dt = 0; dt < 4; ++dt) o2[dt] = (f32x4){0.f, 0.f, 0.f, 0.f};
#pragma unroll
            for (int i = 0; i < 4; ++i) { f32x4 sa, sb, ta, tb; bf16x8 v1[4], v2[4];
                attn_lds_logits(lds, 32 * i, qf, sa, sb, v1, r, q4); attn_lds_logits(lds, 128 + 32 * i, qf, ta, tb, v2, r, q4);
                softmax_pv_step2(sa, sb, m, lsum, o, v1, ta, tb, m2, l2, o2, v2); }
            attn_merge(m, lsum, o, m2, l2, o2);
            attn_store(MIX + rowq * D + SSMW + h * HD + 4 * q4, lsum, o);
        }
    }
    __syncthreads();
}
constexpr int NAV_STRIDE = 520, NA_WV_OFF = 512 * AK_STRIDE * 2, NA_WB_OFF = NA_WV_OFF + 64 * NAV_STRIDE * 2;
static_assert(NA_WB_OFF + 15 * 32 * 4 <= LDS_CTL_OFF && ATT_V_OFF + 64 * AV_STRIDE * 2 <= NA_WB_OFF, "NA lds map");
__device__ __forceinline__ void na_stage_window(LAS unsigned char* lds, const bf16_t* kg, const bf16_t* vg, int row0, int nrows, int tid) {
    LAS bf16_t* kl = (LAS bf16_t*)lds; LAS bf16_t* vl = (LAS bf16_t*)(lds + NA_WV_OFF);
    const int ntok = nrows * 64;
#pragma unroll 1
    for (int i0 = 0; i0 < 8; i0 += 4) {
#pragma unroll
        for (int i = i0; i < i0 + 4; ++i) { const int c = tid + NWAVES * 64 * i, tok = c >> 3, part = c & 7;
            if (tok < ntok) *(LAS bf16x8*)(kl + tok * AK_STRIDE + part * 8) = ldg8(kg + (size_t)(row0 * GW + tok) * NAW + part * 8); }
    }
#pragma unroll 1
    for (int i0 = 0; i0 < 8; i0 += 4) {
#pragma unroll
        for (int i = i0; i < i0 + 4; ++i) { const int c = tid + NWAVES * 64 * i, d = c >> 6, part = c & 63;
            if (part * 8 < ntok) *(LAS bf16x8*)(vl + d * NAV_STRIDE + part * 8) = ldg8(vg + (size_t)d * DSEQ + row0 * GW + part * 8); }
    }
}
__device__ __forceinline__ void attn_na_phase(LAS unsigned char* lds, int l, int vcu, int G) {
    const int tid = tid_opaque(), lane = tid & 63, wave = __builtin_amdgcn_readfirstlane(tid >> 6), r = lane & 15, q4 = lane >> 4;
    const bf16_t* Q = (const bf16_t*)(PWS + WS_Q); const bf16_t* K = (const bf16_t*)(PWS + WS_K); const bf16_t* VT = (const bf16_t*)(PWS + WS_VT);
    bf16_t* MIX = (bf16_t*)(PWS + WS_MIX);
    const float* rpb_l = PIN(27) + (size_t)l * NH * 15 * 31;
    const int koff = 8 * (r >> 2) + (r & 3);
    constexpr int NT = 2, IR = 2 * NT;
    const int nb = wave & 3, rl0 = wave >> 2;
    const int qcol = nb * 16 + r;
    int kc0 = nb * 16 - 8; kc0 = kc0 < 0 ? 0 : (kc0 > GW - 32 ? GW - 32 : kc0);
    int cs = qcol - 8; cs = cs < 0 ? 0 : (cs > GW - 16 ? GW - 16 : cs);
    int bidx[8];
#pragma unroll
    for (int i = 0; i < 8; ++i) { const int kcol = kc0 + 8 * q4 + i; const bool valid = kcol >= cs && kcol < cs + 16;
        int dc = kcol - qcol + 15; dc = dc < 0 ? 0 : (dc > 30 ? 30 : dc); bidx[i] = valid ? dc : 31; }
    for (int it = vcu; it < DB * NH * (GW / IR); it += G) {
        const int rg = it % (GW / IR), h = (it / (GW / IR)) % NH, b = it / ((GW / IR) * NH);
        const int R0 = rg * IR;
        int lo = R0 - 4; lo = lo < 0 ? 0 : (lo > GW - 8 ? GW - 8 : lo);
        int hi = R0 + IR - 1 - 4; hi = (hi < 0 ? 0 : (hi > GW - 8 ? GW - 8 : hi)) + 7;
        const bf16_t* kg = K + ((size_t)MC + (size_t)b * DSEQ) * NAW + h * HD;
        const bf16_t* vg = VT + (size_t)MC * NAW + (size_t)(b * NH + h) * HD * DSEQ;
        __syncthreads();
        attn_stage_kv(lds, (const bf16_t*)(PWS + WS_CK) + (((size_t)l * DB + b) * NH + h) * PAST * HD, HD, (const bf16_t*)(PWS + WS_CVT) + (((size_t)l * DB + b) * NH + h) * HD * PAST, tid);
        if (tid < 15 * 32) { const int dr = tid >> 5, dc = tid & 31; ((LAS float*)(lds + NA_WB_OFF))[tid] = dc < 31 ? rpb_l[(size_t)h * 15 * 31 + dr * 31 + dc] * 1.4426950408889634f : -1e30f; }
        __syncthreads();
        f32x4 o[NT][4]; float m[NT], ls[NT];
        const bf16_t* qbase = Q + ((size_t)MC + (size_t)b * DSEQ + (R0 + rl0) * GW + qcol) * NAW + h * HD + 8 * q4;
#pragma unroll
        for (int t = 0; t < NT; ++t) {
            bf16x8 qf[2]; qf[0] = ldg8(qbase + (size_t)t * 2 * GW * NAW); qf[1] = ldg8(qbase + (size_t)t * 2 * GW * NAW + 32);
            m[t] = -1e30f; ls[t] = 0.f;
#pragma unroll
            for (int dt = 0; dt < 4; ++dt) o[t][dt] = (f32x4){0.f, 0.f, 0.f, 0.f};
#pragma unroll 2
            for (int k0 = 0; k0 < PAST; k0 += 32) { f32x4 sa, sb; bf16x8 v1[4];
                attn_lds_logits(lds, k0, qf, sa, sb, v1, r, q4);
                softmax_pv_step(sa, sb, m[t], ls[t], o[t], v1); }
            __builtin_amdgcn_sched_barrier(0);
        }
        const LAS float* btab = (const LAS float*)(lds + NA_WB_OFF);
#pragma unroll 1
        for (int pass = 0; pass < 2; ++pass) {
            const int base = lo + 8 * pass, nrows = pass == 0 ? 8 : hi - (lo + 8) + 1;
            __syncthreads();
            na_stage_window(lds, kg, vg, base, nrows, tid);
            __syncthreads();
#pragma unroll
            for (int t = 0; t < NT; ++t) {
                const int row = R0 + rl0 + 2 * t;
                bf16x8 qf[2]; qf[0] = ldg8(qbase + (size_t)t * 2 * GW * NAW); qf[1] = ldg8(qbase + (size_t)t * 2 * GW * NAW + 32);
                int rs = row - 4; rs = rs < 0 ? 0 : (rs > GW - 8 ? GW - 8 : rs);
#pragma unroll 1
                for (int sl = 0; sl < nrows; ++sl) {
                    const int wr = base + sl;
                    if (wr < rs || wr >= rs + 8) continue;
                    const LAS bf16_t* ka = (const LAS bf16_t*)lds + (sl * GW + kc0 + koff) * AK_STRIDE + 8 * q4;
                    const LAS bf16_t* vl = (const LAS bf16_t*)(lds + NA_WV_OFF) + r * NAV_STRIDE + sl * GW + kc0 + 8 * q4;
                    const bf16x8 a0 = *(const LAS bf16x8*)ka, a1 = *(const LAS bf16x8*)(ka + 32), b0 = *(const LAS bf16x8*)(ka + 4 * AK_STRIDE), b1 = *(const LAS bf16x8*)(ka + 4 * AK_STRIDE + 32);
                    bf16x8 vf[4];
#pragma unroll
                    for (int dt = 0; dt < 4; ++dt) vf[dt] = *(const LAS bf16x8*)(vl + dt * 16 * NAV_STRIDE);
                    f32x4 sa, sb; qk_tiles(a0, a1, b0, b1, qf, sa, sb);
                    const LAS float* brow = btab + (wr - row + 7) * 32;
#pragma unroll
                    for (int i = 0; i < 4; ++i) { sa[i] = fmaf(sa[i], QK_SCALE_LOG2E, brow[bidx[i]]); sb[i] = fmaf(sb[i], QK_SCALE_LOG2E, brow[bidx[4 + i]]); }
                    softmax_pv_step(sa, sb, m[t], ls[t], o[t], vf);
                }
                __builtin_amdgcn_sched_barrier(0);
            }
        }
#pragma unroll
        for (int t = 0; t < NT; ++t) {
            const size_t rowq = (size_t)MC + (size_t)b * DSEQ + (R0 + rl0 + 2 * t) * GW + qcol;
            attn_store(MIX + rowq * D + SSMW + h * HD + 4 * q4, ls[t], o[t]);
        }
    }
    __syncthreads();
}
constexpr int GT_STRIDE = 136;
__device__ __forceinline__ void gate_phase(LAS unsigned char* lds, int l, int first, int stride) {
    const int tid = tid_opaque(), lane = tid & 63, wave = __builtin_amdgcn_readfirstlane(tid >> 6), r = lane & 15, q4 = lane >> 4;
    LAS bf16_t* vt = (LAS bf16_t*)lds;
    const bf16_t* VG = (const bf16_t*)(PWS + WS_VG); const bf16_t* U = (const bf16_t*)(PWS + WS_U);
    const bf16_t* wsb = (const bf16_t*)(PWS + WS_WSB) + (size_t)l * 4 * 128 * 128;
    const float* bs = PIN(29) + (size_t)l * 4 * 128;
    bf16_t* MIX = (bf16_t*)(PWS + WS_MIX);
    for (int it = first; it < MT / 128; it += stride) {
        const size_t base = (size_t)it * 128;
        const int i = wave * 16 + r;
        bf16x8 bfrag[4][4];
#pragma unroll
        for (int g = 0; g < 4; ++g)
#pragma unroll
            for (int ks = 0; ks < 4; ++ks) bfrag[g][ks] = ldg8(wsb + ((size_t)g * 128 + i) * 128 + 8 * q4 + 32 * ks);
        __syncthreads();
        {
            const int t = tid >> 2, qc = tid & 3;
            const u32x4* vr = (const u32x4*)(VG + (base + t) * GMW + 64 * qc);
            u32x4 raw[8];
#pragma unroll
            for (int j = 0; j < 8; ++j) raw[j] = vr[j];
            float x[64]; float sm = 0.f;
#pragma unroll
            for (int j = 0; j < 8; ++j)
#pragma unroll
                for (int e = 0; e < 4; ++e) { x[8 * j + 2 * e] = __uint_as_float(raw[j][e] << 16); x[8 * j + 2 * e + 1] = __uint_as_float(raw[j][e] & 0xffff0000u); sm += x[8 * j + 2 * e] + x[8 * j + 2 * e + 1]; }
            sm += __shfl_xor(sm, 1); sm += __shfl_xor(sm, 2);
            const float mean = sm * (1.f / GMW);
            float sq = 0.f;
#pragma unroll
            for (int c = 0; c < 64; ++c) { x[c] -= mean; sq += x[c] * x[c]; }
            sq += __shfl_xor(sq, 1); sq += __shfl_xor(sq, 2);
            const float rstd = rsqrtf(sq * (1.f / GMW) + 1e-5f);
#pragma unroll
            for (int c = 0; c < 64; ++c) vt[(64 * qc + c) * GT_STRIDE + t] = f2bf(x[c] * rstd);
        }
        __syncthreads();
#pragma unroll
        for (int g = 0; g < 4; ++g) {
            f32x4 acc[4];
            uint2 uu[4];
#pragma unroll
            for (int ct = 0; ct < 4; ++ct) { acc[ct] = (f32x4){0.f, 0.f, 0.f, 0.f}; uu[ct] = *(const uint2*)(U + (base + i) * GMW + g * 64 + ct * 16 + 4 * q4); }
            const float bsv = bs[g * 128 + i];
#pragma unroll
            for (int ks = 0; ks < 4; ++ks)
#pragma unroll
                for (int ct = 0; ct < 4; ++ct) {
                    const bf16x8 afrag = *(const LAS bf16x8*)(vt + (g * 64 + ct * 16 + r) * GT_STRIDE + 32 * ks + 8 * q4);
                    acc[ct] = __builtin_amdgcn_mfma_f32_16x16x32_bf16(afrag, bfrag[g][ks], acc[ct], 0, 0, 0);
                }
#pragma unroll
            for (int ct = 0; ct < 4; ++ct) {
                const int ch = g * 64 + ct * 16 + 4 * q4;
                const float u0 = __uint_as_float(uu[ct].x << 16), u1 = __uint_as_float(uu[ct].x & 0xffff0000u), u2 = __uint_as_float(uu[ct].y << 16), u3 = __uint_as_float(uu[ct].y & 0xffff0000u);
                uint2 w; w.x = pg8::cvt_pk_bf16(u0 * (acc[ct][0] + bsv), u1 * (acc[ct][1] + bsv)); w.y = pg8::cvt_pk_bf16(u2 * (acc[ct][2] + bsv), u3 * (acc[ct][3] + bsv));
                *(uint2*)(MIX + (base + i) * D + SSMW + NAW + ch) = w;
            }
        }
    }
    __syncthreads();
}
constexpr int CH = 64, NCHUNK = MT / CH;
constexpr int BU_STRIDE = 132, SB_STRIDE = 136, YB_STRIDE = 264;
constexpr int SSM_WAVE_BYTES = 16 * BU_STRIDE * 4 + 16 * SB_STRIDE * 2, SSM_YB_OFF = NWAVES * SSM_WAVE_BYTES;
static_assert(SSM_WAVE_BYTES % 16 == 0 && SSM_YB_OFF + CH * YB_STRIDE * 2 <= LDS_CTL_OFF, "ssm lds map");
__device__ __forceinline__ float2 cmul(float2 a, float2 b) { return make_float2(a.x * b.x - a.y * b.y, a.x * b.y + a.y * b.x); }
__device__ __forceinline__ float2 cfma(float2 a, float2 b, float2 c) { return make_float2(fmaf(a.x, b.x, fmaf(-a.y, b.y, c.x)), fmaf(a.x, b.y, fmaf(a.y, b.x, c.y))); }
__device__ __forceinline__ void ssm_load_bm(bf16x8 (&bm)[8], const bf16x8* BMFg, int lane) {
#pragma unroll
    for (int tau = 0; tau < 8; ++tau) bm[tau] = BMFg[tau * 64 + lane];
}
__device__ __forceinline__ bf16x8 ssm_load_u(const float* XS, size_t trow0, int g, int r, int q4) {
    const f32x4* src = (const f32x4*)(XS + (trow0 + r) * SSMW + g * SC + 8 * (q4 & 1));
    const f32x4 a = src[0], b = src[1];
    const float u[8] = {a[0], a[1], a[2], a[3], b[0], b[1], b[2], b[3]};
    u32x4 w; unsigned ww[4];
#pragma unroll
    for (int i = 0; i < 4; ++i) {
        const unsigned hp = pg8::cvt_pk_bf16(u[2 * i], u[2 * i + 1]);
        const unsigned lp = pg8::cvt_pk_bf16(u[2 * i] - __uint_as_float(hp << 16), u[2 * i + 1] - __uint_as_float(hp & 0xffff0000u));
        ww[i] = (q4 & 2) ? lp : hp;
    }
    w.x = ww[0]; w.y = ww[1]; w.z = ww[2]; w.w = ww[3];
    return __builtin_bit_cast(bf16x8, w);
}
__device__ __forceinline__ void ssm_bu_to_lds(LAS float* bul, const bf16x8 (&bm)[8], const bf16x8 uf, int r, int q4) {
#pragma unroll
    for (int tau = 0; tau < 8; ++tau) {
        const f32x4 d = __builtin_amdgcn_mfma_f32_16x16x32_bf16(bm[tau], uf, (f32x4){0.f, 0.f, 0.f, 0.f}, 0, 0, 0);
        *(LAS f32x4*)(bul + r * BU_STRIDE + 16 * tau + 4 * q4) = d;
    }
}
template <int DIR> __device__ __forceinline__ void ssm_dir_a(const bf16x8 (&uf)[4], LAS float* bul, const float2* LB, float2* E, int l, int g, int ci, int lane, int r, int q4) {
    constexpr int d = DIR;
    const int pbase = ((l * 2 + d) * SG + g) * SP;
    const float2 lb = LB[pbase + lane];
    bf16x8 bm[8]; ssm_load_bm(bm, (const bf16x8*)(PWS + WS_BMF) + (size_t)((l * 2 + d) * SG + g) * 8 * 64, lane);
    float2 s = make_float2(0.f, 0.f);
    const LAS float* brd = bul + 2 * lane;
#pragma unroll
    for (int si = 0; si < 4; ++si) {
        ssm_bu_to_lds(bul, bm, uf[d ? 3 - si : si], r, q4);
#pragma unroll
        for (int step = 0; step < 16; ++step) { const f32x2 bv2 = *(const LAS f32x2*)(brd + (d ? 15 - step : step) * BU_STRIDE); s = cfma(lb, s, make_float2(bv2[0], bv2[1])); }
    }
    E[((size_t)ci * 2 + d) * SG * SP + g * SP + lane] = s;
}
__device__ __forceinline__ void ssm_pass_a(LAS unsigned char* lds, int l, int vcu, int G) {
    const int tid = tid_opaque(), lane = tid & 63, wave = __builtin_amdgcn_readfirstlane(tid >> 6), r = lane & 15, q4 = lane >> 4;
    LAS float* bul = (LAS float*)(lds + wave * SSM_WAVE_BYTES);
    const float* XS = (const float*)(PWS + WS_XSSM);
    const float2* LB = (const float2*)(PWS + WS_SSMP); const float2* BB = (const float2*)(PWS + WS_SSMP + 64 * 1024);
    float2* E = (float2*)(PWS + WS_E);
    for (int ci = vcu; ci < NCHUNK; ci += G) {
#pragma unroll 1
        for (int gi = 0; gi < 2; ++gi) {
            const int g = wave * 2 + gi;
            bf16x8 uf[4];
#pragma unroll
            for (int sub = 0; sub < 4; ++sub) uf[sub] = ssm_load_u(XS, (size_t)ci * CH + sub * 16, g, r, q4);
            ssm_dir_a<0>(uf, bul, LB, E, l, g, ci, lane, r, q4);
            ssm_dir_a<1>(uf, bul, LB, E, l, g, ci, lane, r, q4);
        }
    }
}
__device__ __forceinline__ void ssm_carry(int l, int vcu, int G) {
    const int tid = tid_opaque(), lane = tid & 63, wave = __builtin_amdgcn_readfirstlane(tid >> 6);
    const float2* LB = (const float2*)(PWS + WS_SSMP);
    const float2* E = (const float2*)(PWS + WS_E); float2* SIN = (float2*)(PWS + WS_SIN);
    const float* st0 = PIN(5);
    for (int wi = wave * G + vcu; wi < (BATCH + DB) * 2 * SG; wi += G * NWAVES) {
        const bool lat = wi < DB * 2 * SG;
        const int w2 = lat ? wi : wi - DB * 2 * SG, g = w2 % SG, d = (w2 / SG) & 1, sq = w2 / (2 * SG);
        const int nC = lat ? DSEQ / CH : SEQ / CH, cbase = lat ? MC / CH + sq * (DSEQ / CH) : sq * (SEQ / CH);
        float2 lt = LB[((l * 2 + d) * SG + g) * SP + lane];
#pragma unroll
        for (int i = 0; i < 6; ++i) lt = cmul(lt, lt);
        float2 s = make_float2(0.f, 0.f);
        if (lat) { const float* st = st0 + (((((size_t)sq * DEPTH + l) * 2 + d) * SG + g) * SP + lane) * 2; s = make_float2(st[0], st[1]); }
        const size_t off = (size_t)d * SG * SP + g * SP + lane, cs = (size_t)2 * SG * SP;
        if (lat) {
#pragma unroll 1
            for (int k0 = 0; k0 < DSEQ / CH; k0 += 32) {
                float2 e[32];
#pragma unroll
                for (int k = 0; k < 32; ++k) e[k] = E[(size_t)(cbase + (d ? DSEQ / CH - 1 - (k0 + k) : k0 + k)) * cs + off];
#pragma unroll
                for (int k = 0; k < 32; ++k) { SIN[(size_t)(cbase + (d ? DSEQ / CH - 1 - (k0 + k) : k0 + k)) * cs + off] = s; s = cfma(lt, s, e[k]); }
            }
        } else {
            float2 e[SEQ / CH];
#pragma unroll
            for (int k = 0; k < SEQ / CH; ++k) e[k] = E[(size_t)(cbase + (d ? SEQ / CH - 1 - k : k)) * cs + off];
#pragma unroll
            for (int k = 0; k < SEQ / CH; ++k) { SIN[(size_t)(cbase + (d ? SEQ / CH - 1 - k : k)) * cs + off] = s; s = cfma(lt, s, e[k]); }
        }
    }
}
template <int DIR> __device__ __forceinline__ void ssm_dir_b(f32x4 (&yg)[4], const bf16x8 (&uf)[4], LAS float* bul, LAS bf16_t* sbw, const float2* LB, const float2* SIN,
                                                          int l, int g, int ci, bool lat, int sq, bool edge_chunk, int lane, int r, int q4) {
    constexpr int d = DIR;
    const int pbase = ((l * 2 + d) * SG + g) * SP;
    const float2 lb = LB[pbase + lane];
    float2 s = SIN[((size_t)ci * 2 + d) * SG * SP + g * SP + lane];
    bf16x8 bm[8]; ssm_load_bm(bm, (const bf16x8*)(PWS + WS_BMF) + (size_t)((l * 2 + d) * SG + g) * 8 * 64, lane);
    bf16x8 cf[4];
    { const bf16x8* cff = (const bf16x8*)(PWS + WS_CFF) + (size_t)((l * 2 + d) * SG + g) * 4 * 64 + lane;
#pragma unroll
      for (int ks = 0; ks < 4; ++ks) cf[ks] = cff[ks * 64]; }
    const LAS float* brd = bul + 2 * lane; LAS bf16_t* swr = sbw + 2 * lane; const LAS bf16_t* srd = sbw + r * SB_STRIDE + 8 * q4;
#pragma unroll
    for (int si = 0; si < 4; ++si) {
        constexpr int dummy = 0; (void)dummy;
        const int sub = d ? 3 - si : si;
        ssm_bu_to_lds(bul, bm, uf[sub], r, q4);
        f32x2 buv[16];
#pragma unroll
        for (int step = 0; step < 16; ++step) buv[step] = *(const LAS f32x2*)(brd + (d ? 15 - step : step) * BU_STRIDE);
#pragma unroll
        for (int step = 0; step < 16; ++step) { s = cfma(lb, s, make_float2(buv[step][0], buv[step][1]));
            *(LAS unsigned*)(swr + (d ? 15 - step : step) * SB_STRIDE) = pg8::cvt_pk_bf16(s.x, s.y); }
#pragma unroll
        for (int ks = 0; ks < 4; ++ks) {
            const bf16x8 sf = *(const LAS bf16x8*)(srd + 32 * ks);
            yg[sub] = __builtin_amdgcn_mfma_f32_16x16x32_bf16(cf[ks], sf, yg[sub], 0, 0, 0);
        }
    }
    if (!lat && edge_chunk) { float* o = POUT + O_ST + (((((size_t)sq * DEPTH + l) * 2 + d) * SG + g) * SP + lane) * 2; o[0] = s.x; o[1] = s.y; }
}
__device__ __forceinline__ void ssm_group_b(f32x4 (&yg)[4], LAS float* bul, LAS bf16_t* sbw, LAS bf16_t* yb, const float* XS, const float2* LB, const float2* BB, const float2* SIN,
                                            int l, int g, int ci, bool lat, int sq, bool first_chunk, bool last_chunk, int lane, int r, int q4) {
#pragma unroll
    for (int s = 0; s < 4; ++s) yg[s] = (f32x4){0.f, 0.f, 0.f, 0.f};
    bf16x8 uf[4];
#pragma unroll
    for (int sub = 0; sub < 4; ++sub) uf[sub] = ssm_load_u(XS, (size_t)ci * CH + sub * 16, g, r, q4);
    ssm_dir_b<0>(yg, uf, bul, sbw, LB, SIN, l, g, ci, lat, sq, last_chunk, lane, r, q4);
    ssm_dir_b<1>(yg, uf, bul, sbw, LB, SIN, l, g, ci, lat, sq, first_chunk, lane, r, q4);
    const f32x4 dv = *(const f32x4*)(PIN(22) + l * SSMW + g * SC + 4 * q4);
#pragma unroll
    for (int sub = 0; sub < 4; ++sub) {
        const int t = sub * 16 + r;
        const f32x4 u = *(const f32x4*)(XS + ((size_t)ci * CH + t) * SSMW + g * SC + 4 * q4);
#pragma unroll
        for (int i = 0; i < 4; ++i) yg[sub][i] = pg8::gelu_fast(fmaf(dv[i], u[i], yg[sub][i]));
        u32x2 w; w[0] = pg8::cvt_pk_bf16(yg[sub][0], yg[sub][1]); w[1] = pg8::cvt_pk_bf16(yg[sub][2], yg[sub][3]);
        *(LAS u32x2*)(yb + t * YB_STRIDE + g * SC + 4 * q4) = w;
    }
}
__device__ __forceinline__ void ssm_pass_b(LAS unsigned char* lds, int l, int vcu, int G) {
    const int tid = tid_opaque(), lane = tid & 63, wave = __builtin_amdgcn_readfirstlane(tid >> 6), r = lane & 15, q4 = lane >> 4;
    LAS float* bul = (LAS float*)(lds + wave * SSM_WAVE_BYTES);
    LAS bf16_t* sbw = (LAS bf16_t*)(lds + wave * SSM_WAVE_BYTES + 16 * BU_STRIDE * 4);
    LAS bf16_t* yb = (LAS bf16_t*)(lds + SSM_YB_OFF);
    const float* XS = (const float*)(PWS + WS_XSSM);
    const float2* LB = (const float2*)(PWS + WS_SSMP); const float2* BB = (const float2*)(PWS + WS_SSMP + 64 * 1024);
    const float2* SIN = (const float2*)(PWS + WS_SIN);
    const bf16_t* glt = (const bf16_t*)(PWS + WS_GLT) + (size_t)l * SSMW * SSMW;
    bf16_t* MIX = (bf16_t*)(PWS + WS_MIX);
    for (int ci = vcu; ci < NCHUNK; ci += G) {
        const bool lat = ci >= MC / CH;
        const int sq = lat ? (ci - MC / CH) / (DSEQ / CH) : ci / (SEQ / CH);
        const int nC = lat ? DSEQ / CH : SEQ / CH, cbase = lat ? MC / CH + sq * (DSEQ / CH) : sq * (SEQ / CH), k = ci - cbase;
        __syncthreads();
        f32x4 yg0[4], yg1[4];
        ssm_group_b(yg0, bul, sbw, yb, XS, LB, BB, SIN, l, wave * 2 + 0, ci, lat, sq, k == 0, k == nC - 1, lane, r, q4);
        ssm_group_b(yg1, bul, sbw, yb, XS, LB, BB, SIN, l, wave * 2 + 1, ci, lat, sq, k == 0, k == nC - 1, lane, r, q4);
        __syncthreads();
        f32x4 z[2][4];
#pragma unroll
        for (int a = 0; a < 2; ++a)
#pragma unroll
            for (int b = 0; b < 4; ++b) z[a][b] = (f32x4){0.f, 0.f, 0.f, 0.f};
#pragma unroll 2
        for (int ks = 0; ks < 8; ++ks) {
            bf16x8 af[2], bfv[4];
#pragma unroll
            for (int a = 0; a < 2; ++a) af[a] = ldg8(glt + (size_t)(wave * 32 + a * 16 + r) * SSMW + 32 * ks + 8 * q4);
#pragma unroll
            for (int b = 0; b < 4; ++b) bfv[b] = *(const LAS bf16x8*)(yb + (b * 16 + r) * YB_STRIDE + 32 * ks + 8 * q4);
#pragma unroll
            for (int a = 0; a < 2; ++a)
#pragma unroll
                for (int b = 0; b < 4; ++b) z[a][b] = __builtin_amdgcn_mfma_f32_16x16x32_bf16(af[a], bfv[b], z[a][b], 0, 0, 0);
        }
        const float* gb = PIN(24) + l * SSMW;
#pragma unroll
        for (int a = 0; a < 2; ++a) {
            const int n = wave * 32 + a * 16 + 4 * q4;
            const f32x4 bv = *(const f32x4*)(gb + n);
#pragma unroll
            for (int b = 0; b < 4; ++b) {
                const f32x4 yv = a ? yg1[b] : yg0[b];
                float o[4];
#pragma unroll
                for (int i = 0; i < 4; ++i) o[i] = yv[i] * __builtin_amdgcn_rcpf(1.f + __builtin_amdgcn_exp2f(-1.4426950408889634f * (z[a][b][i] + bv[i])));
                uint2 w; w.x = pg8::cvt_pk_bf16(o[0], o[1]); w.y = pg8::cvt_pk_bf16(o[2], o[3]);
                *(uint2*)(MIX + ((size_t)ci * CH + b * 16 + r) * D + n) = w;
            }
        }
    }
    __syncthreads();
}

#define XB_TMO      128
#define XB_XCNT(j)  (256  + 64 * (j))
#define XB_XSUB(j)  (1280 + 64 * (j))
#define XB_XGEN(j)  (2304 + 64 * (j))
#define XB_TOP      3328
#define XB_TOPGEN   3392
#define XCD_BAR_WORDS 3456
#define XB_SPIN_CAP (1u << 18)

__device__ __forceinline__ unsigned xb_ld(unsigned* p)              { return __hip_atomic_load(p, __ATOMIC_RELAXED, __HIP_MEMORY_SCOPE_AGENT); }
__device__ __forceinline__ unsigned xb_add(unsigned* p, unsigned v) { return __hip_atomic_fetch_add(p, v, __ATOMIC_RELAXED, __HIP_MEMORY_SCOPE_AGENT); }
__device__ __forceinline__ unsigned xb_xcc_id() { return (unsigned)__builtin_amdgcn_s_getreg((3 << 11) | 20) & 0xFu; }
#define XB_SPIN(cond, bar) do { unsigned _sp = 0; while (cond) { __builtin_amdgcn_s_sleep(1); \
    if ((++_sp & 255u) == 0u) { if (xb_ld(&(bar)[XB_TMO])) break; if (_sp > XB_SPIN_CAP) { atomicAdd(&(bar)[XB_TMO], 1u); break; } } } } while (0)

struct XcdBarrier {
    unsigned* bar; unsigned x;
    volatile LAS unsigned* st;
};

__device__ __forceinline__ XcdBarrier xcd_barrier_post(unsigned* bar, volatile LAS unsigned* st) {
    XcdBarrier b; b.bar = bar; b.x = xb_xcc_id(); b.st = st;
    if (threadIdx.x == 0) (void)xb_add(&bar[XB_XCNT(b.x)], 1u);
    return b;
}
__device__ __forceinline__ void xcd_barrier_complete(unsigned* bar, unsigned x, unsigned& nloc, unsigned& nx) {
    const unsigned G = gridDim.x * gridDim.y * gridDim.z;
    unsigned sum, cnt, mine, sp = 0u;
    for (;;) {
        sum = 0u; cnt = 0u; mine = 0u;
#pragma unroll
        for (unsigned j = 0; j < 16; ++j) { const unsigned c = xb_ld(&bar[XB_XCNT(j)]); sum += c; cnt += (c > 0u) ? 1u : 0u; mine = (j == x) ? c : mine; }
        if (sum == G) break;
        __builtin_amdgcn_s_sleep(1);
        if ((++sp & 255u) == 0u) { if (xb_ld(&bar[XB_TMO])) break; if (sp > XB_SPIN_CAP) { atomicAdd(&bar[XB_TMO], 1u); break; } }
    }
    nloc = mine > 0u ? mine : 1u; nx = cnt > 0u ? cnt : 1u;
}

__device__ __forceinline__ void xcd_barrier(const XcdBarrier& b) {
    asm volatile("s_waitcnt vmcnt(0)" ::: "memory");
    __syncthreads();
    if (threadIdx.x == 0) {
        unsigned* bar = b.bar;
        __builtin_amdgcn_s_waitcnt(0);
        unsigned nloc = b.st[0], nx = b.st[1];
        if (nloc == 0u) { xcd_barrier_complete(bar, b.x, nloc, nx); b.st[0] = nloc; b.st[1] = nx; }
        const unsigned old = xb_add(&bar[XB_XSUB(b.x)], 1u);
        const unsigned gen = old / nloc;
        if (old + 1u == (gen + 1u) * nloc) {
            __builtin_amdgcn_fence(__ATOMIC_RELEASE, "agent");
            asm volatile("s_waitcnt vmcnt(0)" ::: "memory");
            const unsigned og = xb_add(&bar[XB_TOP], 1u);
            const unsigned tg = og / nx;
            if (og + 1u == (tg + 1u) * nx) xb_add(&bar[XB_TOPGEN], 1u);
            else XB_SPIN(xb_ld(&bar[XB_TOPGEN]) == tg, bar);
            __builtin_amdgcn_fence(__ATOMIC_ACQUIRE, "agent");
            xb_add(&bar[XB_XGEN(b.x)], 1u);
            asm volatile("s_waitcnt vmcnt(0)" ::: "memory");
        } else {
            XB_SPIN(xb_ld(&bar[XB_XGEN(b.x)]) == gen, bar);
            __builtin_amdgcn_fence(__ATOMIC_ACQUIRE, "agent");
            asm volatile("s_waitcnt vmcnt(0)" ::: "memory");
        }
    }
    __syncthreads();
}

__device__ __forceinline__ void passa_arrive(LAS unsigned char* lds, int l) {
    asm volatile("s_waitcnt vmcnt(0)" ::: "memory");
    __syncthreads();
    if (threadIdx.x == 0) {
        unsigned* ctl = (unsigned*)(PWS + WS_CTL); volatile LAS unsigned* st = (volatile LAS unsigned*)(lds + LDS_CTL_OFF);
        const unsigned nloc = st[0], x = xb_xcc_id();
        const unsigned old = xb_add(&ctl[CW_PASSA + 64 * (16 * l + (int)x)], 1u);
        if (old + 1u == nloc) { __builtin_amdgcn_fence(__ATOMIC_RELEASE, "agent"); asm volatile("s_waitcnt vmcnt(0)" ::: "memory"); xb_add(&ctl[CW_PASSA_TOP + 64 * l], 1u); }
    }
}
__device__ __forceinline__ void passa_wait(LAS unsigned char* lds, int l) {
    if (threadIdx.x == 0) {
        unsigned* ctl = (unsigned*)(PWS + WS_CTL); volatile LAS unsigned* st = (volatile LAS unsigned*)(lds + LDS_CTL_OFF);
        const unsigned nx = st[1];
        XB_SPIN(xb_ld(&ctl[CW_PASSA_TOP + 64 * l]) < nx, ctl + CW_BAR);
        __builtin_amdgcn_fence(__ATOMIC_ACQUIRE, "agent"); asm volatile("s_waitcnt vmcnt(0)" ::: "memory");
    }
    __syncthreads();
}

#define PHASE_FN __device__ __forceinline__
PHASE_FN void ph_prologue(LAS unsigned char* lds, int vcu, int G) { prologue_phase(lds, vcu, G); }
PHASE_FN void ph_x0(int vcu, int G) { x0_phase(vcu, G); }
PHASE_FN void ph_ffn_in(LAS unsigned char* lds, int l, int second, int G, int bx) {
    unsigned char* wl = PWS + WS_W + (size_t)l * WL_STRIDE;
    pg8::Gemm g{(const bf16_t*)(PWS + WS_H), (const bf16_t*)(wl + (second ? WO_W1B : WO_W1A)), MT, 2 * FF, D};
    pg8::StaticOrder S; S.init(MT, 2 * FF, G, bx);
    pg8::EpiFfnIn E{l, second};
    pg8::gemm_phase<pg8::EpiFfnIn, pg8::StaticOrder, true, true>(lds, g, S, E);
}
PHASE_FN void ph_res(LAS unsigned char* lds, int l, int kind, int G, int bx) {
    unsigned char* wl = PWS + WS_W + (size_t)l * WL_STRIDE;
    const bool wo = kind == 1;
    pg8::Gemm g{(const bf16_t*)(PWS + (wo ? WS_MIX : WS_ACT)), (const bf16_t*)(wl + (kind == 0 ? WO_W2A : wo ? WO_WOUT : WO_W2B)), MT, D, wo ? D : FF};
    pg8::StaticOrder S; S.init(MT, D, G, bx);
    pg8::EpiRes E{l, kind};
    pg8::gemm_phase<pg8::EpiRes, pg8::StaticOrder, true, true>(lds, g, S, E);
}
PHASE_FN void ph_win(LAS unsigned char* lds, int l, int G, int bx) {
    unsigned char* wl = PWS + WS_W + (size_t)l * WL_STRIDE;
    pg8::Gemm g{(const bf16_t*)(PWS + WS_H), (const bf16_t*)(wl + WO_WIN), MT, INC, D};
    pg8::StaticOrder S; S.init(MT, INC, G, bx);
    pg8::EpiWin E{l};
    pg8::gemm_phase<pg8::EpiWin, pg8::StaticOrder, true, true>(lds, g, S, E);
}
PHASE_FN void ph_mix1(LAS unsigned char* lds, int l, int vcu, int G, int sub) {
    for (int i = 0; i <= ((sub >> 0) & 1); ++i) ssm_pass_a(lds, l, vcu, G);
    passa_arrive(lds, l);
    for (int i = 0; i <= ((sub >> 1) & 1); ++i) attn_ctx_phase(lds, vcu, G);
    for (int i = 0; i <= ((sub >> 2) & 1); ++i) attn_na_phase(lds, l, vcu, G);
    (void)sub;
    passa_wait(lds, l); ssm_carry(l, vcu, G);
}
PHASE_FN void ph_mix2(LAS unsigned char* lds, int l, int vcu, int G) {
    if (G >= 2 && NCHUNK > G && NCHUNK <= 2 * G) { const int h0 = NCHUNK - G; gate_phase(lds, l, vcu >= h0 ? vcu - h0 : MT, G - h0); }
    else gate_phase(lds, l, vcu, G);
    ssm_pass_b(lds, l, vcu, G);
}

__global__ void __launch_bounds__(NWAVES * 64, 2) mega(Params p) {
    extern __shared__ __attribute__((aligned(16))) unsigned char lds_raw[];
    LAS unsigned char* lds = (LAS unsigned char*)lds_raw;
    const int G = gridDim.x, bx = blockIdx.x;
    const int vcu = (G % 8 == 0) ? (bx % 8) * (G / 8) + bx / 8 : bx;
    {
        volatile LAS unsigned* st0 = (volatile LAS unsigned*)(lds + LDS_CTL_OFF);
        if (threadIdx.x < 16) st0[threadIdx.x] = 0u;
        __syncthreads();
        (void)xcd_barrier_post((unsigned*)(PWS + WS_CTL) + CW_BAR, st0);
    }
    for (int ph = p.ph_lo, rep = 0; ph < p.ph_hi;) {
        int Gp = G, vp = vcu, bp = bx; asm volatile("" : "+s"(Gp), "+s"(vp), "+s"(bp));
        if (ph == PH_PRO) { ph_prologue(lds, vp, Gp); }
        else if (ph == PH_X0) { ph_x0(vp, Gp); }
        else {
            const int l = (ph - 2) / PH_PER_LAYER, q = (ph - 2) % PH_PER_LAYER + 2;
            if (q == PH_F1IN) ph_ffn_in(lds, l, 0, Gp, bp);
            else if (q == PH_F2IN) ph_ffn_in(lds, l, 1, Gp, bp);
            else if (q == PH_F1OUT) ph_res(lds, l, 0, Gp, bp);
            else if (q == PH_WOUT) ph_res(lds, l, 1, Gp, bp);
            else if (q == PH_F2OUT) ph_res(lds, l, 2, Gp, bp);
            else if (q == PH_WIN) ph_win(lds, l, Gp, bp);
            else if (q == PH_MIX1) ph_mix1(lds, l, vp, Gp, p.rep_mask >> 16);
            else if (q == PH_MIX2) ph_mix2(lds, l, vp, Gp);
        }
        const int kind = ph < 2 ? ph : (ph - 2) % PH_PER_LAYER + 2;
        const bool again = rep == 0 && ((p.rep_mask >> kind) & 1);
        if (again || ph + 1 < p.ph_hi) {
            if (ph == PH_PRO) cooperative_groups::this_grid().sync();
            else { XcdBarrier bar; bar.bar = (unsigned*)(PWS + WS_CTL) + CW_BAR; bar.x = xb_xcc_id(); bar.st = (volatile LAS unsigned*)(lds + LDS_CTL_OFF); xcd_barrier(bar); }
        }
        if (again) rep = 1; else { rep = 0; ++ph; }
    }
}
}

extern "C" void kernel_launch(void* const* d_in, const int* in_sizes, int n_in, void* d_out, int out_size, void* d_ws, size_t ws_size, hipStream_t stream) {
    static int grid = 0;
    if (grid == 0) {
        if (n_in != 33 || ws_size < WS_END) { fprintf(stderr, "kernel_launch: unexpected n_in %d / ws_size %zu\n", n_in, ws_size); grid = -1; return; }
        int dev = 0, cus = 0;
        if (hipGetDevice(&dev) != hipSuccess || hipDeviceGetAttribute(&cus, hipDeviceAttributeMultiprocessorCount, dev) != hipSuccess) { grid = -1; return; }
        if (hipFuncSetAttribute((const void*)mega, hipFuncAttributeMaxDynamicSharedMemorySize, LDS_BYTES) != hipSuccess) { fprintf(stderr, "hipFuncSetAttribute failed\n"); grid = -1; return; }
        grid = cus;
    }
    if (grid < 0) return;
    Params p{};
    for (int i = 0; i < 33; ++i) p.in[i] = (const float*)d_in[i];
    p.out = (float*)d_out; p.ws = (unsigned char*)d_ws;
    p.ph_lo = 0; p.ph_hi = NPHASES; p.rep_mask = PROBE_REP_MASK;
    if (hipMemsetAsync((char*)d_ws + WS_CTL, 0, WS_MOD + (size_t)DEPTH * 5 * NMOD * D * 4, stream) != hipSuccess) { fprintf(stderr, "memset of control words failed\n"); return; }
    void* args[] = {&p};
    const hipError_t e = hipLaunchCooperativeKernel((const void*)mega, dim3(grid), dim3(NWAVES * 64), args, LDS_BYTES, stream);
    if (e != hipSuccess) fprintf(stderr, "cooperative launch failed: %s (grid %d)\n", hipGetErrorString(e), grid);
}
```

Before: 2.602 ms.

## Hoist and batch global loads ahead of barriers across attention, gating and SSM phases

Global loads are issued in batches into registers before any LDS stores or barriers. This covers K/V staging, Q fragments in the context and neighbourhood attention phases, the gating U values, and the SSM input and gate-weight fragments. The NA window staging clamps indices so loads can be issued unconditionally, and the SSM final-state writes move out of the inner helpers. The goal is to overlap memory latency with barriers and compute instead of serialising load then store. The cost is higher register pressure, which may reduce occupancy or cause spills.

```diff
diff --git a/kernel.hip b/kernel.hip
--- a/kernel.hip
+++ b/kernel.hip
@@ -667,12 +667,15 @@
 }
 __device__ __forceinline__ void attn_stage_kv(LAS unsigned char* lds, const bf16_t* ksrc, int krs, const bf16_t* vsrc, int tid) {
     LAS bf16_t* kl = (LAS bf16_t*)lds; LAS bf16_t* vl = (LAS bf16_t*)(lds + ATT_V_OFF);
-#pragma unroll
-    for (int i = 0; i < 4; ++i) { const int c = tid + NWAVES * 64 * i, row = c >> 3, part = c & 7;
-        *(LAS bf16x8*)(kl + row * AK_STRIDE + part * 8) = ldg8(ksrc + (size_t)row * krs + part * 8); }
-#pragma unroll
-    for (int i = 0; i < 4; ++i) { const int c = tid + NWAVES * 64 * i, d = c >> 5, part = c & 31;
-        *(LAS bf16x8*)(vl + d * AV_STRIDE + part * 8) = ldg8(vsrc + (size_t)d * 256 + part * 8); }
+    bf16x8 kr[4], vr[4];
+#pragma unroll
+    for (int i = 0; i < 4; ++i) { const int c = tid + NWAVES * 64 * i, row = c >> 3, part = c & 7; kr[i] = ldg8(ksrc + (size_t)row * krs + part * 8); }
+#pragma unroll
+    for (int i = 0; i < 4; ++i) { const int c = tid + NWAVES * 64 * i, d = c >> 5, part = c & 31; vr[i] = ldg8(vsrc + (size_t)d * 256 + part * 8); }
+#pragma unroll
+    for (int i = 0; i < 4; ++i) { const int c = tid + NWAVES * 64 * i, row = c >> 3, part = c & 7; *(LAS bf16x8*)(kl + row * AK_STRIDE + part * 8) = kr[i]; }
+#pragma unroll
+    for (int i = 0; i < 4; ++i) { const int c = tid + NWAVES * 64 * i, d = c >> 5, part = c & 31; *(LAS bf16x8*)(vl + d * AV_STRIDE + part * 8) = vr[i]; }
 }
 __device__ __forceinline__ void attn_lds_logits(const LAS unsigned char* lds, int k0, const bf16x8 (&qf)[2], f32x4& sa, f32x4& sb, bf16x8 (&vf)[4], int r, int q4) {
     const LAS bf16_t* ka = (const LAS bf16_t*)lds + (k0 + 8 * (r >> 2) + (r & 3)) * AK_STRIDE + 8 * q4;
@@ -712,14 +715,19 @@
     bf16_t* MIX = (bf16_t*)(PWS + WS_MIX);
     for (int it = vcu; it < BATCH * NH; it += G) {
         const int h = it % NH, b = it / NH;
+        static_assert(SEQ / 16 == 2 * NWAVES, "two tasks per wave");
+        bf16x8 qa[2][2];
+#pragma unroll
+        for (int ti = 0; ti < 2; ++ti) { const size_t rq = (size_t)b * SEQ + (wave + ti * NWAVES) * 16 + r; qa[ti][0] = ldg8(Q + rq * NAW + h * HD + 8 * q4); qa[ti][1] = ldg8(Q + rq * NAW + h * HD + 32 + 8 * q4); }
         __syncthreads();
         attn_stage_kv(lds, K + (size_t)b * SEQ * NAW + h * HD, NAW, VT + (size_t)(b * NH + h) * HD * SEQ, tid);
         __syncthreads();
-#pragma unroll 1
-        for (int task = wave; task < SEQ / 16; task += NWAVES) {
+#pragma unroll
+        for (int ti = 0; ti < 2; ++ti) {
+            const int task = wave + ti * NWAVES;
             const size_t rowq = (size_t)b * SEQ + task * 16 + r;
             bf16x8 qf[2];
-            qf[0] = ldg8(Q + rowq * NAW + h * HD + 8 * q4); qf[1] = ldg8(Q + rowq * NAW + h * HD + 32 + 8 * q4);
+            qf[0] = qa[ti][0]; qf[1] = qa[ti][1];
             f32x4 o[4]; float m = -1e30f, lsum = 0.f;
 #pragma unroll
             for (int dt = 0; dt < 4; ++dt) o[dt] = (f32x4){0.f, 0.f, 0.f, 0.f};
@@ -741,17 +749,19 @@
 __device__ __forceinline__ void na_stage_window(LAS unsigned char* lds, const bf16_t* kg, const bf16_t* vg, int row0, int nrows, int tid) {
     LAS bf16_t* kl = (LAS bf16_t*)lds; LAS bf16_t* vl = (LAS bf16_t*)(lds + NA_WV_OFF);
     const int ntok = nrows * 64;
-#pragma unroll 1
-    for (int i0 = 0; i0 < 8; i0 += 4) {
-#pragma unroll
-        for (int i = i0; i < i0 + 4; ++i) { const int c = tid + NWAVES * 64 * i, tok = c >> 3, part = c & 7;
-            if (tok < ntok) *(LAS bf16x8*)(kl + tok * AK_STRIDE + part * 8) = ldg8(kg + (size_t)(row0 * GW + tok) * NAW + part * 8); }
-    }
-#pragma unroll 1
-    for (int i0 = 0; i0 < 8; i0 += 4) {
-#pragma unroll
-        for (int i = i0; i < i0 + 4; ++i) { const int c = tid + NWAVES * 64 * i, d = c >> 6, part = c & 63;
-            if (part * 8 < ntok) *(LAS bf16x8*)(vl + d * NAV_STRIDE + part * 8) = ldg8(vg + (size_t)d * DSEQ + row0 * GW + part * 8); }
+    {
+        bf16x8 kr[8];
+#pragma unroll
+        for (int i = 0; i < 8; ++i) { const int c = tid + NWAVES * 64 * i, part = c & 7; int tok = c >> 3; tok = tok < ntok ? tok : ntok - 1; kr[i] = ldg8(kg + (size_t)(row0 * GW + tok) * NAW + part * 8); }
+#pragma unroll
+        for (int i = 0; i < 8; ++i) { const int c = tid + NWAVES * 64 * i, tok = c >> 3, part = c & 7; if (tok < ntok) *(LAS bf16x8*)(kl + tok * AK_STRIDE + part * 8) = kr[i]; }
+    }
+    {
+        bf16x8 vr[8];
+#pragma unroll
+        for (int i = 0; i < 8; ++i) { const int c = tid + NWAVES * 64 * i, d = c >> 6; int part = c & 63; part = part * 8 < ntok ? part : (ntok >> 3) - 1; vr[i] = ldg8(vg + (size_t)d * DSEQ + row0 * GW + part * 8); }
+#pragma unroll
+        for (int i = 0; i < 8; ++i) { const int c = tid + NWAVES * 64 * i, d = c >> 6, part = c & 63; if (part * 8 < ntok) *(LAS bf16x8*)(vl + d * NAV_STRIDE + part * 8) = vr[i]; }
     }
 }
 __device__ __forceinline__ void attn_na_phase(LAS unsigned char* lds, int l, int vcu, int G) {
@@ -776,15 +786,18 @@
         int hi = R0 + IR - 1 - 4; hi = (hi < 0 ? 0 : (hi > GW - 8 ? GW - 8 : hi)) + 7;
         const bf16_t* kg = K + ((size_t)MC + (size_t)b * DSEQ) * NAW + h * HD;
         const bf16_t* vg = VT + (size_t)MC * NAW + (size_t)(b * NH + h) * HD * DSEQ;
+        const bf16_t* qbase = Q + ((size_t)MC + (size_t)b * DSEQ + (R0 + rl0) * GW + qcol) * NAW + h * HD + 8 * q4;
+        bf16x8 qa[NT][2];
+#pragma unroll
+        for (int t = 0; t < NT; ++t) { qa[t][0] = ldg8(qbase + (size_t)t * 2 * GW * NAW); qa[t][1] = ldg8(qbase + (size_t)t * 2 * GW * NAW + 32); }
         __syncthreads();
         attn_stage_kv(lds, (const bf16_t*)(PWS + WS_CK) + (((size_t)l * DB + b) * NH + h) * PAST * HD, HD, (const bf16_t*)(PWS + WS_CVT) + (((size_t)l * DB + b) * NH + h) * HD * PAST, tid);
         if (tid < 15 * 32) { const int dr = tid >> 5, dc = tid & 31; ((LAS float*)(lds + NA_WB_OFF))[tid] = dc < 31 ? rpb_l[(size_t)h * 15 * 31 + dr * 31 + dc] * 1.4426950408889634f : -1e30f; }
         __syncthreads();
         f32x4 o[NT][4]; float m[NT], ls[NT];
-        const bf16_t* qbase = Q + ((size_t)MC + (size_t)b * DSEQ + (R0 + rl0) * GW + qcol) * NAW + h * HD + 8 * q4;
 #pragma unroll
         for (int t = 0; t < NT; ++t) {
-            bf16x8 qf[2]; qf[0] = ldg8(qbase + (size_t)t * 2 * GW * NAW); qf[1] = ldg8(qbase + (size_t)t * 2 * GW * NAW + 32);
+            bf16x8 qf[2]; qf[0] = qa[t][0]; qf[1] = qa[t][1];
             m[t] = -1e30f; ls[t] = 0.f;
 #pragma unroll
             for (int dt = 0; dt < 4; ++dt) o[t][dt] = (f32x4){0.f, 0.f, 0.f, 0.f};
@@ -804,7 +817,7 @@
 #pragma unroll
             for (int t = 0; t < NT; ++t) {
                 const int row = R0 + rl0 + 2 * t;
-                bf16x8 qf[2]; qf[0] = ldg8(qbase + (size_t)t * 2 * GW * NAW); qf[1] = ldg8(qbase + (size_t)t * 2 * GW * NAW + 32);
+                bf16x8 qf[2]; qf[0] = qa[t][0]; qf[1] = qa[t][1];
                 int rs = row - 4; rs = rs < 0 ? 0 : (rs > GW - 8 ? GW - 8 : rs);
 #pragma unroll 1
                 for (int sl = 0; sl < nrows; ++sl) {
@@ -849,6 +862,11 @@
         for (int g = 0; g < 4; ++g)
 #pragma unroll
             for (int ks = 0; ks < 4; ++ks) bfrag[g][ks] = ldg8(wsb + ((size_t)g * 128 + i) * 128 + 8 * q4 + 32 * ks);
+        uint2 uu[4][4]; float bsv[4];
+#pragma unroll
+        for (int g = 0; g < 4; ++g) { bsv[g] = bs[g * 128 + i];
+#pragma unroll
+            for (int ct = 0; ct < 4; ++ct) uu[g][ct] = *(const uint2*)(U + (base + i) * GMW + g * 64 + ct * 16 + 4 * q4); }
         __syncthreads();
         {
             const int t = tid >> 2, qc = tid & 3;
@@ -875,10 +893,8 @@
 #pragma unroll
         for (int g = 0; g < 4; ++g) {
             f32x4 acc[4];
-            uint2 uu[4];
-#pragma unroll
-            for (int ct = 0; ct < 4; ++ct) { acc[ct] = (f32x4){0.f, 0.f, 0.f, 0.f}; uu[ct] = *(const uint2*)(U + (base + i) * GMW + g * 64 + ct * 16 + 4 * q4); }
-            const float bsv = bs[g * 128 + i];
+#pragma unroll
+            for (int ct = 0; ct < 4; ++ct) acc[ct] = (f32x4){0.f, 0.f, 0.f, 0.f};
 #pragma unroll
             for (int ks = 0; ks < 4; ++ks)
 #pragma unroll
@@ -889,8 +905,8 @@
 #pragma unroll
             for (int ct = 0; ct < 4; ++ct) {
                 const int ch = g * 64 + ct * 16 + 4 * q4;
-                const float u0 = __uint_as_float(uu[ct].x << 16), u1 = __uint_as_float(uu[ct].x & 0xffff0000u), u2 = __uint_as_float(uu[ct].y << 16), u3 = __uint_as_float(uu[ct].y & 0xffff0000u);
-                uint2 w; w.x = pg8::cvt_pk_bf16(u0 * (acc[ct][0] + bsv), u1 * (acc[ct][1] + bsv)); w.y = pg8::cvt_pk_bf16(u2 * (acc[ct][2] + bsv), u3 * (acc[ct][3] + bsv));
+                const float u0 = __uint_as_float(uu[g][ct].x << 16), u1 = __uint_as_float(uu[g][ct].x & 0xffff0000u), u2 = __uint_as_float(uu[g][ct].y << 16), u3 = __uint_as_float(uu[g][ct].y & 0xffff0000u);
+                uint2 w; w.x = pg8::cvt_pk_bf16(u0 * (acc[ct][0] + bsv[g]), u1 * (acc[ct][1] + bsv[g])); w.y = pg8::cvt_pk_bf16(u2 * (acc[ct][2] + bsv[g]), u3 * (acc[ct][3] + bsv[g]));
                 *(uint2*)(MIX + (base + i) * D + SSMW + NAW + ch) = w;
             }
         }
@@ -907,9 +923,7 @@
 #pragma unroll
     for (int tau = 0; tau < 8; ++tau) bm[tau] = BMFg[tau * 64 + lane];
 }
-__device__ __forceinline__ bf16x8 ssm_load_u(const float* XS, size_t trow0, int g, int r, int q4) {
-    const f32x4* src = (const f32x4*)(XS + (trow0 + r) * SSMW + g * SC + 8 * (q4 & 1));
-    const f32x4 a = src[0], b = src[1];
+__device__ __forceinline__ bf16x8 ssm_cvt_u(const f32x4 a, const f32x4 b, int q4) {
     const float u[8] = {a[0], a[1], a[2], a[3], b[0], b[1], b[2], b[3]};
     u32x4 w; unsigned ww[4];
 #pragma unroll
@@ -921,6 +935,10 @@
     w.x = ww[0]; w.y = ww[1]; w.z = ww[2]; w.w = ww[3];
     return __builtin_bit_cast(bf16x8, w);
 }
+__device__ __forceinline__ bf16x8 ssm_load_u(const float* XS, size_t trow0, int g, int r, int q4) {
+    const f32x4* src = (const f32x4*)(XS + (trow0 + r) * SSMW + g * SC + 8 * (q4 & 1));
+    return ssm_cvt_u(src[0], src[1], q4);
+}
 __device__ __forceinline__ void ssm_bu_to_lds(LAS float* bul, const bf16x8 (&bm)[8], const bf16x8 uf, int r, int q4) {
 #pragma unroll
     for (int tau = 0; tau < 8; ++tau) {
@@ -928,7 +946,7 @@
         *(LAS f32x4*)(bul + r * BU_STRIDE + 16 * tau + 4 * q4) = d;
     }
 }
-template <int DIR> __device__ __forceinline__ void ssm_dir_a(const bf16x8 (&uf)[4], LAS float* bul, const float2* LB, float2* E, int l, int g, int ci, int lane, int r, int q4) {
+template <int DIR> __device__ __forceinline__ float2 ssm_dir_a(const bf16x8 (&uf)[4], LAS float* bul, const float2* LB, int l, int g, int lane, int r, int q4) {
     constexpr int d = DIR;
     const int pbase = ((l * 2 + d) * SG + g) * SP;
     const float2 lb = LB[pbase + lane];
@@ -941,24 +959,36 @@
 #pragma unroll
         for (int step = 0; step < 16; ++step) { const f32x2 bv2 = *(const LAS f32x2*)(brd + (d ? 15 - step : step) * BU_STRIDE); s = cfma(lb, s, make_float2(bv2[0], bv2[1])); }
     }
-    E[((size_t)ci * 2 + d) * SG * SP + g * SP + lane] = s;
+    return s;
 }
 __device__ __forceinline__ void ssm_pass_a(LAS unsigned char* lds, int l, int vcu, int G) {
     const int tid = tid_opaque(), lane = tid & 63, wave = __builtin_amdgcn_readfirstlane(tid >> 6), r = lane & 15, q4 = lane >> 4;
     LAS float* bul = (LAS float*)(lds + wave * SSM_WAVE_BYTES);
     const float* XS = (const float*)(PWS + WS_XSSM);
-    const float2* LB = (const float2*)(PWS + WS_SSMP); const float2* BB = (const float2*)(PWS + WS_SSMP + 64 * 1024);
+    const float2* LB = (const float2*)(PWS + WS_SSMP);
     float2* E = (float2*)(PWS + WS_E);
     for (int ci = vcu; ci < NCHUNK; ci += G) {
-#pragma unroll 1
-        for (int gi = 0; gi < 2; ++gi) {
-            const int g = wave * 2 + gi;
-            bf16x8 uf[4];
-#pragma unroll
-            for (int sub = 0; sub < 4; ++sub) uf[sub] = ssm_load_u(XS, (size_t)ci * CH + sub * 16, g, r, q4);
-            ssm_dir_a<0>(uf, bul, LB, E, l, g, ci, lane, r, q4);
-            ssm_dir_a<1>(uf, bul, LB, E, l, g, ci, lane, r, q4);
-        }
+        bf16x8 uf[2][4];
+        {
+            f32x4 ur[2][4][2];
+#pragma unroll
+            for (int gi = 0; gi < 2; ++gi)
+#pragma unroll
+                for (int sub = 0; sub < 4; ++sub) { const f32x4* src = (const f32x4*)(XS + ((size_t)ci * CH + sub * 16 + r) * SSMW + (wave * 2 + gi) * SC + 8 * (q4 & 1)); ur[gi][sub][0] = src[0]; ur[gi][sub][1] = src[1]; }
+#pragma unroll
+            for (int gi = 0; gi < 2; ++gi)
+#pragma unroll
+                for (int sub = 0; sub < 4; ++sub) uf[gi][sub] = ssm_cvt_u(ur[gi][sub][0], ur[gi][sub][1], q4);
+        }
+        float2 se[2][2];
+        se[0][0] = ssm_dir_a<0>(uf[0], bul, LB, l, wave * 2 + 0, lane, r, q4);
+        se[0][1] = ssm_dir_a<1>(uf[0], bul, LB, l, wave * 2 + 0, lane, r, q4);
+        se[1][0] = ssm_dir_a<0>(uf[1], bul, LB, l, wave * 2 + 1, lane, r, q4);
+        se[1][1] = ssm_dir_a<1>(uf[1], bul, LB, l, wave * 2 + 1, lane, r, q4);
+#pragma unroll
+        for (int gi = 0; gi < 2; ++gi)
+#pragma unroll
+            for (int d = 0; d < 2; ++d) E[((size_t)ci * 2 + d) * SG * SP + (wave * 2 + gi) * SP + lane] = se[gi][d];
     }
 }
 __device__ __forceinline__ void ssm_carry(int l, int vcu, int G) {
@@ -994,8 +1024,8 @@
         }
     }
 }
-template <int DIR> __device__ __forceinline__ void ssm_dir_b(f32x4 (&yg)[4], const bf16x8 (&uf)[4], LAS float* bul, LAS bf16_t* sbw, const float2* LB, const float2* SIN,
-                                                          int l, int g, int ci, bool lat, int sq, bool edge_chunk, int lane, int r, int q4) {
+template <int DIR> __device__ __forceinline__ float2 ssm_dir_b(f32x4 (&yg)[4], const bf16x8 (&uf)[4], LAS float* bul, LAS bf16_t* sbw, const float2* LB, const float2* SIN,
+                                                          int l, int g, int ci, int lane, int r, int q4) {
     constexpr int d = DIR;
     const int pbase = ((l * 2 + d) * SG + g) * SP;
     const float2 lb = LB[pbase + lane];
@@ -1023,24 +1053,20 @@
             yg[sub] = __builtin_amdgcn_mfma_f32_16x16x32_bf16(cf[ks], sf, yg[sub], 0, 0, 0);
         }
     }
-    if (!lat && edge_chunk) { float* o = POUT + O_ST + (((((size_t)sq * DEPTH + l) * 2 + d) * SG + g) * SP + lane) * 2; o[0] = s.x; o[1] = s.y; }
-}
-__device__ __forceinline__ void ssm_group_b(f32x4 (&yg)[4], LAS float* bul, LAS bf16_t* sbw, LAS bf16_t* yb, const float* XS, const float2* LB, const float2* BB, const float2* SIN,
-                                            int l, int g, int ci, bool lat, int sq, bool first_chunk, bool last_chunk, int lane, int r, int q4) {
+    return s;
+}
+__device__ __forceinline__ void ssm_group_b(f32x4 (&yg)[4], float2 (&sfin)[2], const bf16x8 (&uf)[4], const f32x4 (&us)[4], LAS float* bul, LAS bf16_t* sbw, LAS bf16_t* yb, const float2* LB, const float2* SIN,
+                                            int l, int g, int ci, int lane, int r, int q4) {
 #pragma unroll
     for (int s = 0; s < 4; ++s) yg[s] = (f32x4){0.f, 0.f, 0.f, 0.f};
-    bf16x8 uf[4];
-#pragma unroll
-    for (int sub = 0; sub < 4; ++sub) uf[sub] = ssm_load_u(XS, (size_t)ci * CH + sub * 16, g, r, q4);
-    ssm_dir_b<0>(yg, uf, bul, sbw, LB, SIN, l, g, ci, lat, sq, last_chunk, lane, r, q4);
-    ssm_dir_b<1>(yg, uf, bul, sbw, LB, SIN, l, g, ci, lat, sq, first_chunk, lane, r, q4);
     const f32x4 dv = *(const f32x4*)(PIN(22) + l * SSMW + g * SC + 4 * q4);
+    sfin[0] = ssm_dir_b<0>(yg, uf, bul, sbw, LB, SIN, l, g, ci, lane, r, q4);
+    sfin[1] = ssm_dir_b<1>(yg, uf, bul, sbw, LB, SIN, l, g, ci, lane, r, q4);
 #pragma unroll
     for (int sub = 0; sub < 4; ++sub) {
         const int t = sub * 16 + r;
-        const f32x4 u = *(const f32x4*)(XS + ((size_t)ci * CH + t) * SSMW + g * SC + 4 * q4);
-#pragma unroll
-        for (int i = 0; i < 4; ++i) yg[sub][i] = pg8::gelu_fast(fmaf(dv[i], u[i], yg[sub][i]));
+#pragma unroll
+        for (int i = 0; i < 4; ++i) yg[sub][i] = pg8::gelu_fast(fmaf(dv[i], us[sub][i], yg[sub][i]));
         u32x2 w; w[0] = pg8::cvt_pk_bf16(yg[sub][0], yg[sub][1]); w[1] = pg8::cvt_pk_bf16(yg[sub][2], yg[sub][3]);
         *(LAS u32x2*)(yb + t * YB_STRIDE + g * SC + 4 * q4) = w;
     }
@@ -1060,32 +1086,54 @@
         const int sq = lat ? (ci - MC / CH) / (DSEQ / CH) : ci / (SEQ / CH);
         const int nC = lat ? DSEQ / CH : SEQ / CH, cbase = lat ? MC / CH + sq * (DSEQ / CH) : sq * (SEQ / CH), k = ci - cbase;
         __syncthreads();
-        f32x4 yg0[4], yg1[4];
-        ssm_group_b(yg0, bul, sbw, yb, XS, LB, BB, SIN, l, wave * 2 + 0, ci, lat, sq, k == 0, k == nC - 1, lane, r, q4);
-        ssm_group_b(yg1, bul, sbw, yb, XS, LB, BB, SIN, l, wave * 2 + 1, ci, lat, sq, k == 0, k == nC - 1, lane, r, q4);
+        bf16x8 uf[2][4]; f32x4 us[2][4];
+        {
+            f32x4 ur[2][4][2];
+#pragma unroll
+            for (int gi = 0; gi < 2; ++gi)
+#pragma unroll
+                for (int sub = 0; sub < 4; ++sub) { const f32x4* src = (const f32x4*)(XS + ((size_t)ci * CH + sub * 16 + r) * SSMW + (wave * 2 + gi) * SC + 8 * (q4 & 1)); ur[gi][sub][0] = src[0]; ur[gi][sub][1] = src[1]; }
+#pragma unroll
+            for (int gi = 0; gi < 2; ++gi)
+#pragma unroll
+                for (int sub = 0; sub < 4; ++sub) us[gi][sub] = *(const f32x4*)(XS + ((size_t)ci * CH + sub * 16 + r) * SSMW + (wave * 2 + gi) * SC + 4 * q4);
+#pragma unroll
+            for (int gi = 0; gi < 2; ++gi)
+#pragma unroll
+                for (int sub = 0; sub < 4; ++sub) uf[gi][sub] = ssm_cvt_u(ur[gi][sub][0], ur[gi][sub][1], q4);
+        }
+        f32x4 yg0[4], yg1[4]; float2 sf0[2], sf1[2];
+        ssm_group_b(yg0, sf0, uf[0], us[0], bul, sbw, yb, LB, SIN, l, wave * 2 + 0, ci, lane, r, q4);
+        ssm_group_b(yg1, sf1, uf[1], us[1], bul, sbw, yb, LB, SIN, l, wave * 2 + 1, ci, lane, r, q4);
+        const float* gb = PIN(24) + l * SSMW;
+        bf16x8 af[8][2];
+#pragma unroll
+        for (int ks = 0; ks < 8; ++ks)
+#pragma unroll
+            for (int a = 0; a < 2; ++a) af[ks][a] = ldg8(glt + (size_t)(wave * 32 + a * 16 + r) * SSMW + 32 * ks + 8 * q4);
+        f32x4 gbv[2];
+#pragma unroll
+        for (int a = 0; a < 2; ++a) gbv[a] = *(const f32x4*)(gb + wave * 32 + a * 16 + 4 * q4);
         __syncthreads();
         f32x4 z[2][4];
 #pragma unroll
         for (int a = 0; a < 2; ++a)
 #pragma unroll
             for (int b = 0; b < 4; ++b) z[a][b] = (f32x4){0.f, 0.f, 0.f, 0.f};
-#pragma unroll 2
+#pragma unroll
         for (int ks = 0; ks < 8; ++ks) {
-            bf16x8 af[2], bfv[4];
-#pragma unroll
-            for (int a = 0; a < 2; ++a) af[a] = ldg8(glt + (size_t)(wave * 32 + a * 16 + r) * SSMW + 32 * ks + 8 * q4);
+            bf16x8 bfv[4];
 #pragma unroll
             for (int b = 0; b < 4; ++b) bfv[b] = *(const LAS bf16x8*)(yb + (b * 16 + r) * YB_STRIDE + 32 * ks + 8 * q4);
 #pragma unroll
             for (int a = 0; a < 2; ++a)
 #pragma unroll
-                for (int b = 0; b < 4; ++b) z[a][b] = __builtin_amdgcn_mfma_f32_16x16x32_bf16(af[a], bfv[b], z[a][b], 0, 0, 0);
-        }
-        const float* gb = PIN(24) + l * SSMW;
+                for (int b = 0; b < 4; ++b) z[a][b] = __builtin_amdgcn_mfma_f32_16x16x32_bf16(af[ks][a], bfv[b], z[a][b], 0, 0, 0);
+        }
 #pragma unroll
         for (int a = 0; a < 2; ++a) {
             const int n = wave * 32 + a * 16 + 4 * q4;
-            const f32x4 bv = *(const f32x4*)(gb + n);
+            const f32x4 bv = gbv[a];
 #pragma unroll
             for (int b = 0; b < 4; ++b) {
                 const f32x4 yv = a ? yg1[b] : yg0[b];
@@ -1095,6 +1143,14 @@
                 uint2 w; w.x = pg8::cvt_pk_bf16(o[0], o[1]); w.y = pg8::cvt_pk_bf16(o[2], o[3]);
                 *(uint2*)(MIX + ((size_t)ci * CH + b * 16 + r) * D + n) = w;
             }
+        }
+        if (!lat) {
+#pragma unroll
+            for (int gi = 0; gi < 2; ++gi)
+#pragma unroll
+                for (int d = 0; d < 2; ++d)
+                    if (d ? k == 0 : k == nC - 1) { const float2 sv = gi ? sf1[d] : sf0[d];
+                        float* o = POUT + O_ST + (((((size_t)sq * DEPTH + l) * 2 + d) * SG + wave * 2 + gi) * SP + lane) * 2; o[0] = sv.x; o[1] = sv.y; }
         }
     }
     __syncthreads();
```

Result: no change. 2.601 ms (median of 2 runs) (-0.0%).
